# Performance work log

Measured on AMD Instinct MI355X. Metric: run time of the kernel, lower is better.

The kernel has to match this reference:

```python
"""Hybrid diffusion / flow-matching backbone: DEPTH layers over latent tokens with an un-noised context prefix.

Inputs:
  x      (BATCH, SEQ, D_MODEL)     noisy latent tokens (flattened grid, row = t // GRID_W, col = t % GRID_W)
  c      (BATCH, D_MODEL)          timestep + pooled-condition vector (adaLN for latent tokens)
  ctx    (BATCH, CTX_LEN, D_MODEL) context tokens (no positions)
  c_ctx  (D_MODEL,)                learned constant modulation vector for context tokens
  plus per-layer weights (stacked over even / odd layers).
Even layers: grouped-query attention (qk-RMSNorm, 2-D axial rotary) || multi-head latent attention,
  one combined input projection, SiLU gate path, concatenated heads, one output projection.
Odd layers: bidirectional order-2 Hyena gated long convolution with SiLU gate path.
Output: (BATCH, SEQ, D_MODEL) latent stream after the final RMSNorm.
"""
import math
import jax, jax.numpy as jnp
from jax import lax

D_MODEL = 1024
BATCH = 8
SEQ = 4096
DEPTH = 2

CTX_LEN = 256
GRID_W = 64
Q_BLOCK = 128
ROPE_BASE = 10000.0
EPS = 1e-6

GQA_HEADS = 8
GQA_KV_HEADS = 2
GQA_HEAD_DIM = 64
MLA_HEADS = 8
MLA_Q_RANK = 256
MLA_KV_RANK = 128
MLA_NOPE_DIM = 64
MLA_ROPE_DIM = 32
MLA_V_DIM = 64
ATTN_WIDTH = GQA_HEADS * GQA_HEAD_DIM + MLA_HEADS * MLA_V_DIM
ATTN_SPLITS = (GQA_HEADS * GQA_HEAD_DIM, GQA_KV_HEADS * GQA_HEAD_DIM, GQA_KV_HEADS * GQA_HEAD_DIM,
               MLA_Q_RANK, MLA_KV_RANK, MLA_ROPE_DIM, ATTN_WIDTH)
ATTN_IN = (GQA_HEADS + 2 * GQA_KV_HEADS) * GQA_HEAD_DIM + MLA_Q_RANK + MLA_KV_RANK + MLA_ROPE_DIM + ATTN_WIDTH
HY_WIDTH = D_MODEL
HY_ORDER = 2
HY_SHORT = 3
HY_BANDS = 16
HY_EMB = 1 + 2 * HY_BANDS
HY_FFN = 64
HY_FAST_DECAY = 0.3
HY_SLOW_DECAY = 1.5
HY_DECAY_TARGET = 1e-2


def _f32(a):
    return a.astype(jnp.float32)


def split_cols(p, sizes):
    out, start = [], 0
    for n in sizes:
        out.append(p[..., start:start + n])
        start += n
    return out


def rms_norm(x, w):
    xf = _f32(x)
    y = xf * lax.rsqrt(jnp.mean(xf * xf, axis=-1, keepdims=True) + EPS)
    return (y * _f32(w)).astype(x.dtype)


def modulate(x, norm_w, shift, scale):
    return rms_norm(x, norm_w) * (1 + scale) + shift


def axial_rope_tables(n_tokens, rot_dim):
    n_rows = n_tokens // GRID_W
    rows = jnp.repeat(jnp.arange(n_rows, dtype=jnp.int32), GRID_W)
    cols = jnp.tile(jnp.arange(GRID_W, dtype=jnp.int32), n_rows)
    quarter = rot_dim // 4
    inv_freq = ROPE_BASE ** (-jnp.arange(quarter, dtype=jnp.float32) / quarter)
    ang_r = _f32(rows)[:, None] * inv_freq
    ang_c = _f32(cols)[:, None] * inv_freq
    return (jnp.cos(ang_r), jnp.sin(ang_r), jnp.cos(ang_c), jnp.sin(ang_c))


def rotate_pairs(x, cos, sin):
    a, b = jnp.split(x, 2, axis=-1)
    return jnp.concatenate([a * cos - b * sin, b * cos + a * sin], axis=-1)


def apply_axial_rope(x, tables):
    cr, sr, cc, sc = (t[:, None, :].astype(x.dtype) for t in tables)
    xr, xc = jnp.split(x, 2, axis=-1)
    return jnp.concatenate([rotate_pairs(xr, cr, sr), rotate_pairs(xc, cc, sc)], axis=-1)


def block_attention(q, k, v, scale):
    B, Lq, Hkv, G, d = q.shape
    nb = Lq // Q_BLOCK
    kf, vf = _f32(k), _f32(v)
    qb = jnp.moveaxis(q.reshape(B, nb, Q_BLOCK, Hkv, G, d), 1, 0)

    def one_block(qi):
        s = jnp.einsum("bqhgd,bkhd->bhgqk", _f32(qi), kf) * scale
        p = jax.nn.softmax(s, axis=-1)
        return jnp.einsum("bhgqk,bkhe->bqhge", p, vf)

    o = lax.map(one_block, qb)
    return jnp.moveaxis(o, 0, 1).reshape(B, Lq, Hkv * G, v.shape[-1]).astype(v.dtype)


def attn_project(h, w_in, q_norm_w, k_norm_w, cq_norm_w, ckv_norm_w, w_uq, w_ukv, rope_a, rope_m):
    B, L, _ = h.shape
    q_a, k_a, v_a, c_q, c_kv, k_pe, gate = split_cols(h @ w_in, ATTN_SPLITS)
    q_a = rms_norm(q_a.reshape(B, L, GQA_HEADS, GQA_HEAD_DIM), q_norm_w)
    k_a = rms_norm(k_a.reshape(B, L, GQA_KV_HEADS, GQA_HEAD_DIM), k_norm_w)
    v_a = v_a.reshape(B, L, GQA_KV_HEADS, GQA_HEAD_DIM)
    q_m = (rms_norm(c_q, cq_norm_w) @ w_uq).reshape(B, L, MLA_HEADS, MLA_NOPE_DIM + MLA_ROPE_DIM)
    kv_m = (rms_norm(c_kv, ckv_norm_w) @ w_ukv).reshape(B, L, MLA_HEADS, MLA_NOPE_DIM + MLA_V_DIM)
    q_nope, q_pe = q_m[..., :MLA_NOPE_DIM], q_m[..., MLA_NOPE_DIM:]
    k_nope, v_m = kv_m[..., :MLA_NOPE_DIM], kv_m[..., MLA_NOPE_DIM:]
    k_pe = k_pe.reshape(B, L, 1, MLA_ROPE_DIM)
    if rope_a is not None:
        q_a = apply_axial_rope(q_a, rope_a)
        k_a = apply_axial_rope(k_a, rope_a)
        q_pe = apply_axial_rope(q_pe, rope_m)
        k_pe = apply_axial_rope(k_pe, rope_m)
    q_m = jnp.concatenate([q_nope, q_pe], axis=-1)
    k_m = jnp.concatenate([k_nope, jnp.broadcast_to(k_pe, (B, L, MLA_HEADS, MLA_ROPE_DIM))], axis=-1)
    return q_a, k_a, v_a, q_m, k_m, v_m, gate


def attn_mixer(h_lat, h_ctx, w_in, q_norm_w, k_norm_w, cq_norm_w, ckv_norm_w, w_uq, w_ukv, w_out, with_ctx_out):
    L = h_lat.shape[1]
    rope_a = axial_rope_tables(L, GQA_HEAD_DIM)
    rope_m = axial_rope_tables(L, MLA_ROPE_DIM)
    lq_a, lk_a, lv_a, lq_m, lk_m, lv_m, l_gate = attn_project(
        h_lat, w_in, q_norm_w, k_norm_w, cq_norm_w, ckv_norm_w, w_uq, w_ukv, rope_a, rope_m)
    cq_a, ck_a, cv_a, cq_m, ck_m, cv_m, c_gate = attn_project(
        h_ctx, w_in, q_norm_w, k_norm_w, cq_norm_w, ckv_norm_w, w_uq, w_ukv, None, None)

    def mix(q_a, q_m, gate, k_a, v_a, k_m, v_m):
        B, Lq = q_a.shape[:2]
        o_a = block_attention(q_a.reshape(B, Lq, GQA_KV_HEADS, GQA_HEADS // GQA_KV_HEADS, GQA_HEAD_DIM),
                              k_a, v_a, GQA_HEAD_DIM ** -0.5)
        o_m = block_attention(q_m[:, :, :, None, :], k_m, v_m, (MLA_NOPE_DIM + MLA_ROPE_DIM) ** -0.5)
        o = jnp.concatenate([o_a.reshape(B, Lq, -1), o_m.reshape(B, Lq, -1)], axis=-1)
        return (o * jax.nn.silu(gate)) @ w_out

    y_lat = mix(lq_a, lq_m, l_gate,
                jnp.concatenate([ck_a, lk_a], axis=1), jnp.concatenate([cv_a, lv_a], axis=1),
                jnp.concatenate([ck_m, lk_m], axis=1), jnp.concatenate([cv_m, lv_m], axis=1))
    y_ctx = mix(cq_a, cq_m, c_gate, ck_a, cv_a, ck_m, cv_m) if with_ctx_out else None
    return y_lat, y_ctx


def hyena_filters(L, w1, b1, w2, b2, w3, b3, freq):
    t = jnp.linspace(0.0, 1.0, L, dtype=jnp.float32)[:, None]
    w = (2.0 * math.pi / L) * jnp.arange(L, dtype=jnp.float32)[:, None]
    bands = jnp.linspace(1e-4, HY_BANDS - 1, HY_BANDS, dtype=jnp.float32)
    emb = jnp.concatenate([t, jnp.cos(w * bands), -jnp.sin(w * bands)], axis=-1)
    hid = jnp.sin(_f32(freq) * (emb @ _f32(w1) + _f32(b1)))
    hid = jnp.sin(_f32(freq) * (hid @ _f32(w2) + _f32(b2)))
    h = (hid @ _f32(w3) + _f32(b3)).reshape(L, HY_ORDER, 2, HY_WIDTH)
    max_decay = math.log(HY_DECAY_TARGET) / HY_FAST_DECAY
    min_decay = math.log(HY_DECAY_TARGET) / HY_SLOW_DECAY
    deltas = jnp.linspace(min_decay, max_decay, HY_WIDTH, dtype=jnp.float32)
    h = h * jnp.exp(-t * jnp.abs(deltas))[:, None, None, :]
    fwd, bwd = h[:, :, 0], h[:, :, 1]
    kern = jnp.concatenate([fwd, jnp.zeros((1, HY_ORDER, HY_WIDTH), jnp.float32), bwd[:0:-1]], axis=0)
    kern = kern / jnp.sum(jnp.abs(kern), axis=0, keepdims=True)
    return jnp.fft.rfft(kern, axis=0)


def long_conv(u, k_f, skip):
    L = u.shape[1]
    uf = _f32(u)
    y = jnp.fft.irfft(jnp.fft.rfft(uf, n=2 * L, axis=1) * k_f, n=2 * L, axis=1)[:, :L]
    return (y + uf * _f32(skip)).astype(u.dtype)


def short_conv(u, w, b):
    L = u.shape[1]
    pad = HY_SHORT // 2
    up = jnp.pad(u, ((0, 0), (pad, pad), (0, 0)))
    return sum(up[:, j:j + L] * w[j] for j in range(HY_SHORT)) + b


def hyena_mixer(h, w_in, conv_w, conv_b, f_w1, f_b1, f_w2, f_b2, f_w3, f_b3, freq, skip, w_out):
    L = h.shape[1]
    p = h @ w_in
    u = short_conv(p[..., :(HY_ORDER + 1) * HY_WIDTH], conv_w, conv_b)
    gate = p[..., (HY_ORDER + 1) * HY_WIDTH:]
    parts = jnp.split(u, HY_ORDER + 1, axis=-1)
    k_f = hyena_filters(L, f_w1, f_b1, f_w2, f_b2, f_w3, f_b3, freq)
    z = parts[0]
    for o in range(HY_ORDER):
        z = parts[o + 1] * long_conv(z, k_f[:, o], skip[o])
    return (z * jax.nn.silu(gate)) @ w_out


def setup_inputs(seed: int = 0) -> dict:
    key = jax.random.key(seed)
    ks = jax.random.split(key, 32)
    n_attn = (DEPTH + 1) // 2
    n_hy = DEPTH // 2
    f32 = jnp.float32

    def nrm(k, shape, fan_in):
        return jax.random.normal(k, shape, f32) * fan_in ** -0.5

    def gain(k, shape):
        return 1.0 + 0.05 * jax.random.normal(k, shape, f32)

    def small(k, shape, s=0.02):
        return s * jax.random.normal(k, shape, f32)

    return {
        "x": jax.random.normal(ks[0], (BATCH, SEQ, D_MODEL), f32),
        "c": jax.random.normal(ks[1], (BATCH, D_MODEL), f32),
        "ctx": jax.random.normal(ks[2], (BATCH, CTX_LEN, D_MODEL), f32),
        "c_ctx": jax.random.normal(ks[3], (D_MODEL,), f32),
        "ada_w": nrm(ks[4], (DEPTH, D_MODEL, 3 * D_MODEL), D_MODEL),
        "ada_b": small(ks[5], (DEPTH, 3 * D_MODEL)),
        "norm_w": gain(ks[6], (DEPTH, D_MODEL)),
        "attn_w_in": nrm(ks[7], (n_attn, D_MODEL, ATTN_IN), D_MODEL),
        "attn_q_norm": gain(ks[8], (n_attn, GQA_HEAD_DIM)),
        "attn_k_norm": gain(ks[9], (n_attn, GQA_HEAD_DIM)),
        "mla_q_norm": gain(ks[10], (n_attn, MLA_Q_RANK)),
        "mla_kv_norm": gain(ks[11], (n_attn, MLA_KV_RANK)),
        "mla_w_uq": nrm(ks[12], (n_attn, MLA_Q_RANK, MLA_HEADS * (MLA_NOPE_DIM + MLA_ROPE_DIM)), MLA_Q_RANK),
        "mla_w_ukv": nrm(ks[13], (n_attn, MLA_KV_RANK, MLA_HEADS * (MLA_NOPE_DIM + MLA_V_DIM)), MLA_KV_RANK),
        "attn_w_out": nrm(ks[14], (n_attn, ATTN_WIDTH, D_MODEL), ATTN_WIDTH),
        "hy_w_in": nrm(ks[15], (n_hy, D_MODEL, (HY_ORDER + 2) * HY_WIDTH), D_MODEL),
        "hy_conv_w": nrm(ks[16], (n_hy, HY_SHORT, (HY_ORDER + 1) * HY_WIDTH), HY_SHORT),
        "hy_conv_b": small(ks[17], (n_hy, (HY_ORDER + 1) * HY_WIDTH)),
        "hy_ffn_w1": nrm(ks[18], (n_hy, HY_EMB, HY_FFN), HY_EMB),
        "hy_ffn_b1": small(ks[19], (n_hy, HY_FFN), 0.1),
        "hy_ffn_w2": nrm(ks[20], (n_hy, HY_FFN, HY_FFN), HY_FFN),
        "hy_ffn_b2": small(ks[21], (n_hy, HY_FFN), 0.1),
        "hy_ffn_w3": nrm(ks[22], (n_hy, HY_FFN, HY_ORDER * 2 * HY_WIDTH), HY_FFN),
        "hy_ffn_b3": small(ks[23], (n_hy, HY_ORDER * 2 * HY_WIDTH), 0.1),
        "hy_freq": gain(ks[24], (n_hy, HY_FFN)),
        "hy_skip": small(ks[25], (n_hy, HY_ORDER, HY_WIDTH), 0.1),
        "hy_w_out": nrm(ks[26], (n_hy, HY_WIDTH, D_MODEL), HY_WIDTH),
        "final_norm_w": gain(ks[27], (D_MODEL,)),
    }


def reference(x, c, ctx, c_ctx, ada_w, ada_b, norm_w, attn_w_in, attn_q_norm, attn_k_norm,
              mla_q_norm, mla_kv_norm, mla_w_uq, mla_w_ukv, attn_w_out, hy_w_in, hy_conv_w, hy_conv_b,
              hy_ffn_w1, hy_ffn_b1, hy_ffn_w2, hy_ffn_b2, hy_ffn_w3, hy_ffn_b3, hy_freq, hy_skip,
              hy_w_out, final_norm_w):
    last_attn = (DEPTH - 1) - ((DEPTH - 1) % 2)
    s_lat = jax.nn.silu(c)
    s_ctx = jax.nn.silu(c_ctx)
    x_lat, x_ctx = x, ctx
    for i in range(DEPTH):
        j = i // 2
        ctx_update = i < last_attn
        shift, scale, gate = jnp.split(s_lat @ ada_w[i] + ada_b[i], 3, axis=-1)
        h_lat = modulate(x_lat, norm_w[i], shift[:, None], scale[:, None])
        need_ctx = (i % 2 == 0) or ctx_update
        if need_ctx:
            shift_c, scale_c, gate_c = jnp.split(s_ctx @ ada_w[i] + ada_b[i], 3, axis=-1)
            h_ctx = modulate(x_ctx, norm_w[i], shift_c, scale_c)
        if i % 2 == 0:
            y_lat, y_ctx = attn_mixer(h_lat, h_ctx, attn_w_in[j], attn_q_norm[j], attn_k_norm[j],
                                      mla_q_norm[j], mla_kv_norm[j], mla_w_uq[j], mla_w_ukv[j],
                                      attn_w_out[j], ctx_update)
        else:
            hy_args = (hy_w_in[j], hy_conv_w[j], hy_conv_b[j], hy_ffn_w1[j], hy_ffn_b1[j], hy_ffn_w2[j],
                       hy_ffn_b2[j], hy_ffn_w3[j], hy_ffn_b3[j], hy_freq[j], hy_skip[j], hy_w_out[j])
            y_lat = hyena_mixer(h_lat, *hy_args)
            y_ctx = hyena_mixer(h_ctx, *hy_args) if ctx_update else None
        x_lat = x_lat + gate[:, None] * y_lat
        if ctx_update:
            x_ctx = x_ctx + gate_c * y_ctx
    return rms_norm(x_lat, final_norm_w)
```

## Files before the change

kernel.hip:

```cpp
#include <hip/hip_runtime.h>
#include <hip/hip_cooperative_groups.h>
#include <cstdio>
#include <cstdint>
namespace cg = cooperative_groups;

#ifndef MK_LAUNCHES
#define MK_LAUNCHES 1
#endif

#ifndef PROBE_REPEAT
#define PROBE_REPEAT -1
#endif
#ifndef DBG_SKIP
#define DBG_SKIP 0
#endif
#define DEV __device__ __forceinline__
typedef unsigned short bf16_t;
typedef short bf16x8 __attribute__((ext_vector_type(8)));
typedef short s16x4 __attribute__((ext_vector_type(4)));
typedef float f32x16 __attribute__((ext_vector_type(16)));
typedef float f32x4 __attribute__((ext_vector_type(4)));
typedef float f32x2 __attribute__((ext_vector_type(2)));
typedef unsigned u32x4 __attribute__((ext_vector_type(4)));
typedef unsigned u32x2 __attribute__((ext_vector_type(2)));
typedef __bf16 bf16x2_t __attribute__((ext_vector_type(2)));
#define LAS __attribute__((address_space(3)))

constexpr int NB = 8, SEQ = 4096, DM = 1024, CTXL = 256, LK = SEQ + CTXL;
constexpr int NTOK = NB * SEQ, NCTX = NB * CTXL, NALL = NTOK + NCTX;
constexpr int AIN = 2208, AINP = 2304;
constexpr float EPS = 1e-6f;
constexpr float LOG2E = 1.4426950408889634f;
constexpr float QSC_A = 0.125f * LOG2E;
constexpr float QSC_M = 0.10206207261596575f * LOG2E;

constexpr size_t MiB = 1ull << 20;
constexpr size_t WS_WIN = 0;
constexpr size_t WS_WUQ = 5 * MiB;
constexpr size_t WS_WUKV = 6 * MiB;
constexpr size_t WS_WOUT = 7 * MiB;
constexpr size_t WS_HWIN = 9 * MiB;
constexpr size_t WS_HWOUT = 17 * MiB;
constexpr size_t WS_W3 = 19 * MiB;
constexpr size_t WS_HID2 = 20 * MiB;
constexpr size_t WS_MOD0 = 21 * MiB;
constexpr size_t WS_MOD1 = WS_MOD0 + 9 * 3072 * 4;
constexpr size_t WS_SSUM = WS_MOD1 + 8 * 3072 * 4;
constexpr size_t WS_ROPE = WS_SSUM + 2048 * 4;
constexpr size_t WS_GR = 22 * MiB;
constexpr size_t WS_H0 = 64 * MiB;
constexpr size_t WS_PRAW = 136 * MiB;
constexpr size_t WS_QA = 297 * MiB;
constexpr size_t WS_KA = 329 * MiB;
constexpr size_t WS_VA = 338 * MiB;
constexpr size_t WS_CQN = 347 * MiB;
constexpr size_t WS_CKVN = 363 * MiB;
constexpr size_t WS_G = 372 * MiB;
constexpr size_t WS_QM = 64 * MiB;
constexpr size_t WS_KM = 136 * MiB;
constexpr size_t WS_VM = 190 * MiB;
constexpr size_t WS_OG = 226 * MiB;
constexpr size_t WS_H1 = 436 * MiB;
constexpr size_t WS_PT = 64 * MiB;
constexpr size_t WS_OG2 = 320 * MiB;
constexpr size_t WS_CTL = 500 * MiB;
constexpr size_t CTL_BYTES = 16384;
constexpr size_t WS_END = 500 * MiB + CTL_BYTES;
constexpr size_t WS2_KM = 436 * MiB;
constexpr size_t WS2_VM = 190 * MiB;
constexpr size_t WS2_OG = 226 * MiB;

constexpr int LDS_BYTES = 150 * 1024;

DEV float bf2f(bf16_t v) { return __uint_as_float(((unsigned)v) << 16); }
DEV unsigned pk2(float lo, float hi) { f32x2 v = {lo, hi}; bf16x2_t b = __builtin_convertvector(v, bf16x2_t); return __builtin_bit_cast(unsigned, b); }
DEV bf16_t f2bf(float f) { return (bf16_t)(pk2(f, 0.f) & 0xffffu); }
DEV float lo_bf(unsigned w) { return __uint_as_float(w << 16); }
DEV float hi_bf(unsigned w) { return __uint_as_float(w & 0xffff0000u); }
DEV int crow(int r, int hi) { return (r & 3) + 8 * (r >> 2) + 4 * hi; }
DEV float silu(float v) { return v / (1.f + __expf(-v)); }
DEV void unpack8(const u32x4 w, float* v) { v[0] = lo_bf(w.x); v[1] = hi_bf(w.x); v[2] = lo_bf(w.y); v[3] = hi_bf(w.y); v[4] = lo_bf(w.z); v[5] = hi_bf(w.z); v[6] = lo_bf(w.w); v[7] = hi_bf(w.w); }
DEV u32x4 pack8(const float* v) { u32x4 w; w.x = pk2(v[0], v[1]); w.y = pk2(v[2], v[3]); w.z = pk2(v[4], v[5]); w.w = pk2(v[6], v[7]); return w; }

DEV float wave_sum(float v) {
#pragma unroll
    for (int o = 1; o < 64; o <<= 1) v += __shfl_xor(v, o);
    return v;
}
struct Params {
    const float *x, *c, *ctx, *c_ctx, *ada_w, *ada_b, *norm_w, *w_in, *q_norm, *k_norm, *cq_norm, *ckv_norm, *w_uq, *w_ukv, *w_out,
        *hy_w_in, *conv_w, *conv_b, *f_w1, *f_b1, *f_w2, *f_b2, *f_w3, *f_b3, *freq, *skip, *hy_w_out, *final_w;
    float* out; char* ws; int ph_lo, ph_hi;
};

constexpr int G_RS = 144;
constexpr int G_RB = 256 * G_RS, G_CB = 128 * G_RS, G_STAGE = G_RB + G_CB;
constexpr int T_RS = 576;

template <bool TR, class Epi>
DEV void gemm_tile(char* lds, const bf16_t* __restrict__ R, size_t ldr, const bf16_t* __restrict__ C, size_t ldc, int K, const Epi& epi, int ti0, int tj0) {
    const int tid = threadIdx.x, lane = tid & 63, wid = tid >> 6;
    const int wi = wid >> 1, wj = wid & 1, l31 = lane & 31, hi = lane >> 5;
    f32x16 acc[2][2];
#pragma unroll
    for (int a = 0; a < 2; ++a)
#pragma unroll
        for (int b = 0; b < 2; ++b)
#pragma unroll
            for (int r = 0; r < 16; ++r) acc[a][b][r] = 0.f;
    u32x4 rrX[4], rcX[2], rrY[4], rcY[2];
    const bf16_t* Rp; const bf16_t* Cp; int rl_off, cl_off;
    if (TR) { const int c = tid & 31, kr = tid >> 5; Rp = R + (size_t)kr * ldr + c * 8; rl_off = kr * T_RS + c * 16; }
    else { const int lr = tid >> 3, lc = tid & 7; Rp = R + (size_t)lr * ldr + lc * 8; rl_off = lr * G_RS + lc * 16; }
    { const int lr = tid >> 3, lc = tid & 7; Cp = C + (size_t)lr * ldc + lc * 8; cl_off = lr * G_RS + lc * 16; }
    const int nk = K / 64;
    int ra_off[2], cb_off[2];
#pragma unroll
    for (int t = 0; t < 2; ++t) {
        if (TR) { const int g1 = (lane >> 4) & 1, q = (lane & 15) >> 2, p = lane & 3; ra_off[t] = (8 * hi + q) * T_RS + (wi * 64 + t * 32 + 16 * g1 + 4 * p) * 2; }
        else ra_off[t] = (wi * 64 + t * 32 + l31) * G_RS + hi * 16;
        cb_off[t] = G_RB + (wj * 64 + t * 32 + l31) * G_RS + hi * 16;
    }
#define G_LOAD(kt, S) do { const int kk_ = (kt) < nk ? (kt) : nk - 1; \
        if (TR) { _Pragma("unroll") for (int p = 0; p < 4; ++p) rr##S[p] = *(const u32x4*)(Rp + ((size_t)kk_ * 64 + 16 * p) * ldr); } \
        else { _Pragma("unroll") for (int p = 0; p < 4; ++p) rr##S[p] = *(const u32x4*)(Rp + (size_t)(64 * p) * ldr + kk_ * 64); } \
        _Pragma("unroll") for (int p = 0; p < 2; ++p) rc##S[p] = *(const u32x4*)(Cp + (size_t)(64 * p) * ldc + kk_ * 64); } while (0)
#define G_STORE(buf, S) do { char* b_ = lds + (buf) * G_STAGE; \
        if (TR) { _Pragma("unroll") for (int p = 0; p < 4; ++p) *(u32x4*)(b_ + rl_off + 16 * p * T_RS) = rr##S[p]; } \
        else { _Pragma("unroll") for (int p = 0; p < 4; ++p) *(u32x4*)(b_ + rl_off + 64 * p * G_RS) = rr##S[p]; } \
        _Pragma("unroll") for (int p = 0; p < 2; ++p) *(u32x4*)(b_ + G_RB + cl_off + 64 * p * G_RS) = rc##S[p]; } while (0)
#define G_COMPUTE(buf) do { const char* b_ = lds + (buf) * G_STAGE; \
        _Pragma("unroll") for (int ks = 0; ks < 4; ++ks) { bf16x8 fa[2], fb[2]; \
            _Pragma("unroll") for (int t = 0; t < 2; ++t) { \
                if (TR) { \
                    const s16x4 lo = __builtin_bit_cast(s16x4, __builtin_amdgcn_ds_read_tr16_b64_v4i16((LAS s16x4*)(b_ + ra_off[t] + ks * 16 * T_RS))); \
                    const s16x4 hh = __builtin_bit_cast(s16x4, __builtin_amdgcn_ds_read_tr16_b64_v4i16((LAS s16x4*)(b_ + ra_off[t] + (ks * 16 + 4) * T_RS))); \
                    fa[t] = (bf16x8){lo[0], lo[1], lo[2], lo[3], hh[0], hh[1], hh[2], hh[3]}; \
                } else fa[t] = *(const bf16x8*)(b_ + ra_off[t] + ks * 32); \
                fb[t] = *(const bf16x8*)(b_ + cb_off[t] + ks * 32); } \
            _Pragma("unroll") for (int a = 0; a < 2; ++a) _Pragma("unroll") for (int b = 0; b < 2; ++b) acc[a][b] = __builtin_amdgcn_mfma_f32_32x32x16_bf16(fa[a], fb[b], acc[a][b], 0, 0, 0); } } while (0)
    G_LOAD(0, X); G_LOAD(1, Y); G_STORE(0, X);
    __syncthreads();
    for (int kt = 0; kt < nk; kt += 2) {
        G_LOAD(kt + 2, X);
        G_COMPUTE(0);
        G_STORE(1, Y);
        __syncthreads();
        if (kt + 1 >= nk) break;
        G_LOAD(kt + 3, Y);
        G_COMPUTE(1);
        G_STORE(0, X);
        __syncthreads();
    }
#undef G_LOAD
#undef G_STORE
#undef G_COMPUTE
#pragma unroll
    for (int a = 0; a < 2; ++a)
#pragma unroll
        for (int b = 0; b < 2; ++b) epi(ti0 + wi * 64 + a * 32, tj0 + wj * 64 + b * 32, acc[a][b], l31, hi);
}

template <bool TR, class Epi>
DEV void gemm_phase(char* lds, const bf16_t* R, size_t ldr, const bf16_t* C, size_t ldc, int nI, int nJ, int K, const Epi& epi) {
    const int tI = nI / 256, tJ = nJ / 128, nt = tI * tJ;
    for (int t = blockIdx.x; t < nt; t += gridDim.x) {
        const int ti = t / tJ, tj = t % tJ;
        gemm_tile<TR, Epi>(lds, R + (size_t)ti * 256 * ldr, ldr, C + (size_t)tj * 128 * ldc, ldc, K, epi, ti * 256, tj * 128);
    }
}

struct EpiRaw {
    bf16_t* O; size_t ld;
    DEV void operator()(int i0, int j0, const f32x16& a, int l31, int hi) const {
#pragma unroll
        for (int r = 0; r < 16; ++r) O[(size_t)(i0 + crow(r, hi)) * ld + j0 + l31] = f2bf(a[r]);
    }
};
struct EpiUq {
    bf16_t* QM; const float* cos32; const float* sin32;
    DEV void operator()(int i0, int j0, const f32x16& a, int l31, int hi) const {
        const bool pe = (j0 % 96) == 64;
        const int fi = l31 & 7; const bool colang = (l31 & 16) != 0; const bool bpart = (l31 & 8) != 0;
#pragma unroll
        for (int r = 0; r < 16; ++r) {
            const int tok = i0 + crow(r, hi); float v = a[r];
            const float o = __shfl_xor(v, 8);
            if (pe) { const int l = tok & (SEQ - 1); const int pos = colang ? (l & 63) : (l >> 6);
                const float cs = cos32[pos * 8 + fi], sn = sin32[pos * 8 + fi];
                v = bpart ? (v * cs + o * sn) : (v * cs - o * sn); }
            QM[(size_t)tok * 768 + j0 + l31] = f2bf(v * QSC_M);
        }
    }
};
struct EpiUkv {
    bf16_t* KM; bf16_t* VM;
    DEV void operator()(int i0, int j0, const f32x16& a, int l31, int hi) const {
        const int h = j0 >> 7, e = (j0 & 127) + l31;
#pragma unroll
        for (int r = 0; r < 16; ++r) { const size_t row = (size_t)(i0 + crow(r, hi));
            if (e < 64) KM[row * 768 + h * 96 + e] = f2bf(a[r]); else VM[row * 512 + h * 64 + (e - 64)] = f2bf(a[r]); }
    }
};
struct EpiRes {
    const float* base; float* out; const float* mod; float gmul;
    DEV void operator()(int i0, int j0, const f32x16& a, int l31, int hi) const {
        const int b = i0 >> 12; const float g = mod[b * 3072 + 2048 + j0 + l31] * gmul;
#pragma unroll
        for (int h8 = 0; h8 < 2; ++h8) { float bv[8];
#pragma unroll
            for (int r = 0; r < 8; ++r) bv[r] = base[(size_t)(i0 + crow(8 * h8 + r, hi)) * DM + j0 + l31];
#pragma unroll
            for (int r = 0; r < 8; ++r) out[(size_t)(i0 + crow(8 * h8 + r, hi)) * DM + j0 + l31] = bv[r] + g * a[8 * h8 + r]; }
    }
};
struct EpiPT {
    bf16_t* PT;
    DEV void operator()(int i0, int j0, const f32x16& a, int l31, int hi) const {
        const int b = j0 >> 12, l = (j0 & 4095) + l31;
#pragma unroll
        for (int r = 0; r < 16; ++r) PT[((size_t)(b * 4096 + i0 + crow(r, hi))) * 4096 + l] = f2bf(a[r]);
    }
};
struct EpiFilt {
    bf16_t* GR; const float* b3;
    DEV void operator()(int i0, int j0, const f32x16& a, int l31, int hi) const {
        const int t = j0 + l31; const float tn = (float)t * (1.0f / 4095.0f);
        const float dmin = -3.0701134573253945f, dmax = -15.350567286626973f;
#pragma unroll
        for (int r = 0; r < 16; ++r) {
            const int n = i0 + crow(r, hi); const int c = n & 1023, od = n >> 10, o = od >> 1, dir = od & 1;
            const float delta = fabsf(dmin + (float)c * ((dmax - dmin) / 1023.0f));
            const float v = (a[r] + b3[n]) * __expf(-tn * delta);
            bf16_t* g = GR + ((size_t)(o * 1024 + c)) * 8192;
            if (dir == 0) g[4096 - t] = f2bf(v);
            else { if (t == 0) g[0] = 0; else g[4096 + t] = f2bf(v); }
        }
    }
};
DEV void filt_sums(const Params& p) {
    const int wid = threadIdx.x >> 6, lane = threadIdx.x & 63; bf16_t* GR = (bf16_t*)(p.ws + WS_GR); float* ssum = (float*)(p.ws + WS_SSUM);
    for (int row = blockIdx.x * 8 + wid; row < 2048; row += gridDim.x * 8) {
        bf16_t* g = GR + (size_t)row * 8192; float s = 0.f;
        u32x4 w[16];
#pragma unroll
        for (int j = 0; j < 16; ++j) w[j] = *(const u32x4*)(g + (j * 64 + lane) * 8);
#pragma unroll
        for (int j = 0; j < 16; ++j) { float v[8]; unpack8(w[j], v);
            if (j == 0 && lane == 0) v[0] = 0.f;
#pragma unroll
            for (int e = 0; e < 8; ++e) s += fabsf(v[e]); }
        s = wave_sum(s);
        if (lane == 0) ssum[row] = s;
    }
}

namespace pg8 {
#define PG8_LAS __attribute__((address_space(3)))
typedef short bf16x8 __attribute__((ext_vector_type(8)));
typedef float f32x4 __attribute__((ext_vector_type(4)));
typedef unsigned u32x4 __attribute__((ext_vector_type(4)));
constexpr int BM = 256, BK = 64, HALF = 128, HTB = HALF * BK * 2  , STAGE_BYTES = 8 * HTB, NXCD = 8, WGM = 8;

__host__ __device__ __forceinline__ int lds_byte(int r, int c) { const int st = (r >> 4) * 2 + (c >> 5), rr = r & 15, cc = c & 31, ob = rr * 64 + cc * 2; return st * 1024 + (ob ^ (((ob >> 9) & 1) << 5)); }
__host__ __device__ __forceinline__ void stage_rc(int b, int& R, int& C) { const int st = b / 1024, sb = b % 1024, swz = sb ^ (((sb >> 9) & 1) << 5); R = (st >> 1) * 16 + swz / 64; C = (st & 1) * 32 + (swz % 64) / 2; }
__host__ __device__ __forceinline__ int perm32(int rho) { const int n = rho >> 4, i = rho & 15; return 8 * (i >> 2) + 4 * n + (i & 3); }

struct Unit { int pm, pn; };
struct Gemm { const bf16_t* A; const bf16_t* Bt; int M, N, K; };

struct StaticOrder {
    int nM, nN, nwg, G, c;
    __host__ __device__ void init(int M, int N, int G_, int c_) { nM = M / BM; nN = N / BM; nwg = nM * nN; G = G_; c = c_; }
    __host__ __device__ bool next(int i, Unit& u) const {
        const long L = (long)i * G + c; if (L >= nwg) return false;
        int wgid = (int)L; { const int q = nwg / NXCD, r = nwg % NXCD, xcd = wgid % NXCD, off = wgid / NXCD; wgid = (xcd < r ? xcd * (q + 1) : r * (q + 1) + (xcd - r) * q) + off; }
        const int nig = WGM * nN, gid = wgid / nig, fm = gid * WGM, gsz = (nM - fm) < WGM ? (nM - fm) : WGM;
        u.pm = fm + ((wgid % nig) % gsz); u.pn = (wgid % nig) / gsz; return true;
    }
    __device__ __forceinline__ void a_ready(const Unit&) const {}
    __device__ __forceinline__ void done(const Unit&) const {}
};

__device__ __forceinline__ unsigned cvt_pk_bf16(float lo, float hi) { unsigned r; asm volatile("v_cvt_pk_bf16_f32 %0, %1, %2" : "=v"(r) : "v"(lo), "v"(hi)); return r; }
typedef float f32x2 __attribute__((ext_vector_type(2)));

struct EpiBf16 {
    static constexpr bool PERM = true, AFTER_DRAIN = false;
    bf16_t* O; size_t ldc; int split_cols; size_t split_stride;
    __device__ __forceinline__ void operator()(const f32x4 (&acc)[2][2][4][2], const Unit& u, int wr, int wc, int fr, int fq) const {
        const int row0 = u.pm * BM + wr * 64 + fr; int colt = u.pn * BM; bf16_t* base = O;
        if (split_cols) { const int t = colt / split_cols; base += (size_t)t * split_stride; colt -= t * split_cols; }
        const int col0 = colt + wc * 32 + 8 * fq;
#pragma unroll
        for (int ai = 0; ai < 2; ++ai)
#pragma unroll
            for (int m = 0; m < 4; ++m) { bf16_t* rowp = base + (size_t)(row0 + ai * HALF + m * 16) * ldc + col0;
#pragma unroll
                for (int bj = 0; bj < 2; ++bj) { const f32x4 v0 = acc[ai][bj][m][0], v1 = acc[ai][bj][m][1];
                    u32x4 w; w.x = cvt_pk_bf16(v0[0], v0[1]); w.y = cvt_pk_bf16(v0[2], v0[3]); w.z = cvt_pk_bf16(v1[0], v1[1]); w.w = cvt_pk_bf16(v1[2], v1[3]);
                    *(u32x4*)(rowp + bj * HALF) = w; } }
    }
};
struct EpiResF32 {
    static constexpr bool PERM = false, AFTER_DRAIN = false;
    const float* base; float* out; const float* mod; float gmul;
    __device__ __forceinline__ void operator()(const f32x4 (&acc)[2][2][4][2], const Unit& u, int wr, int wc, int fr, int fq) const {
        const int row0 = u.pm * BM + wr * 64 + fr, col0 = u.pn * BM + wc * 32 + 4 * fq, b = (u.pm * BM) >> 12;
        f32x4 g[2][2];
#pragma unroll
        for (int bj = 0; bj < 2; ++bj)
#pragma unroll
            for (int n = 0; n < 2; ++n) g[bj][n] = *(const f32x4*)(mod + b * 3072 + 2048 + col0 + bj * HALF + n * 16) * gmul;
#pragma unroll
        for (int ai = 0; ai < 2; ++ai) {
            f32x4 pre[4][2][2];
#pragma unroll
            for (int m = 0; m < 4; ++m) { const size_t off = (size_t)(row0 + ai * HALF + m * 16) * 1024 + col0;
#pragma unroll
                for (int bj = 0; bj < 2; ++bj)
#pragma unroll
                    for (int n = 0; n < 2; ++n) pre[m][bj][n] = *(const f32x4*)(base + off + bj * HALF + n * 16); }
#pragma unroll
            for (int m = 0; m < 4; ++m) { const size_t off = (size_t)(row0 + ai * HALF + m * 16) * 1024 + col0;
#pragma unroll
                for (int bj = 0; bj < 2; ++bj)
#pragma unroll
                    for (int n = 0; n < 2; ++n) *(f32x4*)(out + off + bj * HALF + n * 16) = pre[m][bj][n] + g[bj][n] * acc[ai][bj][m][n]; }
        }
    }
};
template <class Epi, class Sched, bool ALIGN_EPI = false, bool SP2 = false>
__device__ __forceinline__ void gemm_phase(PG8_LAS unsigned char* lds, const Gemm g, const Sched& S, const Epi& E) {
    const int tid = threadIdx.x, wid = __builtin_amdgcn_readfirstlane(tid >> 6), lane = tid & 63, wr = wid >> 2, wc = wid & 3, fr = lane & 15, fq = lane >> 4;
    const int K = g.K, nt = K / BK;
    unsigned voffA[2], voffB[2];
#pragma unroll
    for (int i = 0; i < 2; ++i) { int R, C; stage_rc(tid * 16 + i * 8192, R, C); const int Rb = Epi::PERM ? ((R & ~31) + perm32(R & 31)) : R;
        voffA[i] = (unsigned)(R * K + C) * 2u; voffB[i] = (unsigned)(Rb * K + C) * 2u; }
    const size_t kstep = (size_t)(BK * 2);
    const size_t hstep = (size_t)HALF * K * 2;
    const size_t tstep = 2 * hstep;
    const unsigned ldsw = (unsigned)wid * 1024u;
    const int aoff = lds_byte(wr * 64 + fr, fq * 8), boff = lds_byte(wc * 32 + fr, fq * 8);
#define PG8_SA(b, h) (((b) * 2 + (h)) * HTB)
#define PG8_SB(b, h) ((4 + (b) * 2 + (h)) * HTB)
#define PG8_STAGE(bufoff, gbase, voff) do { _Pragma("unroll") for (int _i = 0; _i < 2; ++_i) \
        __builtin_amdgcn_global_load_lds((const unsigned*)((const char*)(gbase) + (voff)[_i]), (PG8_LAS unsigned*)(lds + (bufoff) + ldsw + _i * 8192), 16, 0, 0); } while (0)
#define PG8_LDA(dst, b, h) do { _Pragma("unroll") for (int m = 0; m < 4; ++m) _Pragma("unroll") for (int k = 0; k < 2; ++k) dst[m][k] = *(const PG8_LAS bf16x8*)(lds + PG8_SA(b, h) + aoff + m * 2048 + k * 1024); } while (0)
#define PG8_LDB(dst, b, h) do { _Pragma("unroll") for (int n = 0; n < 2; ++n) _Pragma("unroll") for (int k = 0; k < 2; ++k) dst[n][k] = *(const PG8_LAS bf16x8*)(lds + PG8_SB(b, h) + boff + n * 2048 + k * 1024); } while (0)
#define PG8_MMA(ai, bj, At, Bt) do { __builtin_amdgcn_s_setprio(1); _Pragma("unroll") for (int m = 0; m < 4; ++m) _Pragma("unroll") for (int n = 0; n < 2; ++n) _Pragma("unroll") for (int k = 0; k < 2; ++k) \
        acc[ai][bj][m][n] = __builtin_amdgcn_mfma_f32_16x16x32_bf16(Bt[n][k], At[m][k], acc[ai][bj][m][n], 0, 0, 0); __builtin_amdgcn_s_setprio(0); } while (0)
#define PG8_WAIT_V(n) asm volatile("s_waitcnt vmcnt(" #n ")" ::: "memory")
#define PG8_WAIT_L(n) asm volatile("s_waitcnt lgkmcnt(" #n ")" ::: "memory")
#define PG8_BAR __builtin_amdgcn_s_barrier()
#define PG8_SCHED __builtin_amdgcn_sched_barrier(0)
    Unit cur, nxt; int ui = 0;
    if (!S.next(0, cur)) return;
    f32x4 acc[2][2][4][2];
#pragma unroll
    for (int a = 0; a < 2; ++a)
#pragma unroll
        for (int b = 0; b < 2; ++b)
#pragma unroll
            for (int m = 0; m < 4; ++m)
#pragma unroll
                for (int n = 0; n < 2; ++n) acc[a][b][m][n] = (f32x4){0.f, 0.f, 0.f, 0.f};
    bf16x8 At[4][2], B0[2][2], B1[2][2];
    const char* cA = (const char*)g.A + (size_t)cur.pm * tstep; const char* cB = (const char*)g.Bt + (size_t)cur.pn * tstep;
    S.a_ready(cur);
    if constexpr (SP2) {
        PG8_STAGE(PG8_SB(0, 0), cB, voffB); PG8_STAGE(PG8_SB(0, 1), cB + hstep, voffB); PG8_STAGE(PG8_SA(0, 0), cA, voffA); PG8_STAGE(PG8_SA(0, 1), cA + hstep, voffA);
        if (wr == 1) PG8_BAR;
        PG8_WAIT_V(2); PG8_BAR;
        PG8_STAGE(PG8_SB(1, 0), cB + kstep, voffB); PG8_STAGE(PG8_SA(1, 0), cA + kstep, voffA); PG8_STAGE(PG8_SB(1, 1), cB + hstep + kstep, voffB);
        PG8_WAIT_V(6); PG8_BAR;
    } else {
        PG8_STAGE(PG8_SB(0, 0), cB, voffB); PG8_STAGE(PG8_SA(0, 0), cA, voffA); PG8_STAGE(PG8_SB(0, 1), cB + hstep, voffB); PG8_STAGE(PG8_SA(0, 1), cA + hstep, voffA);
        if (wr == 1) PG8_BAR;
        PG8_WAIT_V(4); PG8_BAR;
        PG8_STAGE(PG8_SB(1, 0), cB + kstep, voffB); PG8_STAGE(PG8_SA(1, 0), cA + kstep, voffA); PG8_STAGE(PG8_SB(1, 1), cB + hstep + kstep, voffB);
        PG8_WAIT_V(6); PG8_BAR;
    }
    for (;;) {
        const bool has_next = S.next(ui + 1, nxt);
        const char* nA = has_next ? (const char*)g.A + (size_t)nxt.pm * tstep : cA; const char* nB = has_next ? (const char*)g.Bt + (size_t)nxt.pn * tstep : cB;
        for (int t = 0; t < nt; t += 2) {
            const bool last = (t == nt - 2);
            const char* a1 = cA + (size_t)(t + 1) * kstep;
            const char* a2 = last ? nA : cA + (size_t)(t + 2) * kstep; const char* b2 = last ? nB : cB + (size_t)(t + 2) * kstep;
            const char* a3 = a2 + kstep; const char* b3 = b2 + kstep;
            if (last && has_next) S.a_ready(nxt);
            if constexpr (SP2) {
            PG8_LDB(B0, 0, 0); PG8_LDB(B1, 0, 1); PG8_SCHED; PG8_LDA(At, 0, 0); PG8_STAGE(PG8_SA(1, 1), a1 + hstep, voffA);
            PG8_WAIT_V(8); PG8_WAIT_L(0); PG8_BAR; PG8_MMA(0, 0, At, B0); PG8_MMA(0, 1, At, B1); PG8_BAR; PG8_SCHED;
            PG8_LDA(At, 0, 1); PG8_STAGE(PG8_SB(0, 0), b2, voffB); PG8_STAGE(PG8_SB(0, 1), b2 + hstep, voffB); PG8_STAGE(PG8_SA(0, 0), a2, voffA);
            PG8_WAIT_V(8); PG8_WAIT_L(0); PG8_BAR; PG8_MMA(1, 0, At, B0); PG8_MMA(1, 1, At, B1); PG8_BAR; PG8_SCHED;
            PG8_LDB(B0, 1, 0); PG8_LDB(B1, 1, 1); PG8_SCHED; PG8_LDA(At, 1, 0); PG8_STAGE(PG8_SA(0, 1), a2 + hstep, voffA);
            PG8_WAIT_V(8); PG8_WAIT_L(0); PG8_BAR; PG8_MMA(0, 0, At, B0); PG8_MMA(0, 1, At, B1); PG8_BAR; PG8_SCHED;
            PG8_LDA(At, 1, 1); PG8_STAGE(PG8_SB(1, 0), b3, voffB); PG8_STAGE(PG8_SB(1, 1), b3 + hstep, voffB); PG8_STAGE(PG8_SA(1, 0), a3, voffA);
            PG8_WAIT_V(8); PG8_WAIT_L(0); PG8_BAR; PG8_MMA(1, 0, At, B0); PG8_MMA(1, 1, At, B1); PG8_BAR; PG8_SCHED;
            } else {
            PG8_LDB(B0, 0, 0); PG8_SCHED; PG8_LDA(At, 0, 0); PG8_STAGE(PG8_SA(1, 1), a1 + hstep, voffA);
            PG8_WAIT_L(8); PG8_BAR; PG8_WAIT_L(0); PG8_MMA(0, 0, At, B0); PG8_BAR; PG8_SCHED;
            PG8_LDB(B1, 0, 1); PG8_STAGE(PG8_SB(0, 0), b2, voffB);
            PG8_BAR; PG8_WAIT_L(0); PG8_MMA(0, 1, At, B1); PG8_BAR;
            PG8_LDA(At, 0, 1); PG8_STAGE(PG8_SA(0, 0), a2, voffA);
            PG8_BAR; PG8_WAIT_L(0); PG8_MMA(1, 0, At, B0); PG8_BAR; PG8_SCHED;
            PG8_STAGE(PG8_SB(0, 1), b2 + hstep, voffB);
            PG8_WAIT_V(6); PG8_BAR; PG8_MMA(1, 1, At, B1); PG8_BAR;
            PG8_LDB(B0, 1, 0); PG8_SCHED; PG8_LDA(At, 1, 0); PG8_STAGE(PG8_SA(0, 1), a2 + hstep, voffA);
            PG8_WAIT_L(8); PG8_BAR; PG8_WAIT_L(0); PG8_MMA(0, 0, At, B0); PG8_BAR; PG8_SCHED;
            PG8_LDB(B1, 1, 1); PG8_STAGE(PG8_SB(1, 0), b3, voffB);
            PG8_BAR; PG8_WAIT_L(0); PG8_MMA(0, 1, At, B1); PG8_BAR;
            PG8_LDA(At, 1, 1); PG8_STAGE(PG8_SA(1, 0), a3, voffA);
            PG8_BAR; PG8_WAIT_L(0); PG8_MMA(1, 0, At, B0); PG8_BAR; PG8_SCHED;
            PG8_STAGE(PG8_SB(1, 1), b3 + hstep, voffB);
            PG8_WAIT_V(6); PG8_BAR; PG8_MMA(1, 1, At, B1); PG8_BAR;
            }
        }
        if constexpr (ALIGN_EPI) { if (wr == 0) PG8_BAR; }
        if constexpr (!Epi::AFTER_DRAIN) { E(acc, cur, wr, wc, fr, fq); S.done(cur); }
        if (!has_next) break;
#pragma unroll
        for (int a = 0; a < 2; ++a)
#pragma unroll
            for (int b = 0; b < 2; ++b)
#pragma unroll
                for (int m = 0; m < 4; ++m)
#pragma unroll
                    for (int n = 0; n < 2; ++n) acc[a][b][m][n] = (f32x4){0.f, 0.f, 0.f, 0.f};
        cur = nxt; cA = nA; cB = nB; ++ui;
        if constexpr (ALIGN_EPI) { if (wr == 1) PG8_BAR; }
    }
    PG8_WAIT_V(0);
    if constexpr (!ALIGN_EPI) { if (wr == 0) PG8_BAR; }
    PG8_BAR;
    if constexpr (Epi::AFTER_DRAIN) { E.fused(acc, cur, wr, wc, fr, fq, lds, wid, lane); S.done(cur); }
#undef PG8_SA
#undef PG8_SB
#undef PG8_STAGE
#undef PG8_LDA
#undef PG8_LDB
#undef PG8_MMA
#undef PG8_WAIT_V
#undef PG8_WAIT_L
#undef PG8_BAR
#undef PG8_SCHED
}
}

DEV void transpose_item(char* lds, const float* W, int K, int N, int Npad, bf16_t* WT, int item) {
    float* tile = (float*)lds;
    const int nb = Npad / 64, kb = item / nb, nbi = item % nb, k0 = kb * 64, n0 = nbi * 64;
    const int tid = threadIdx.x;
    { const int kk = tid >> 4, n4 = (tid & 15) * 4;
#pragma unroll
        for (int p = 0; p < 2; ++p) { f32x4 v = {0.f, 0.f, 0.f, 0.f}; if (n0 + n4 < N) v = *(const f32x4*)(W + (size_t)(k0 + kk + 32 * p) * N + n0 + n4);
            float* d = tile + (kk + 32 * p) * 65 + n4; d[0] = v.x; d[1] = v.y; d[2] = v.z; d[3] = v.w; } }
    __syncthreads();
    { const int n = tid >> 3, kc = tid & 7; float v[8];
#pragma unroll
        for (int j = 0; j < 8; ++j) v[j] = tile[(kc * 8 + j) * 65 + n];
        *(u32x4*)(WT + (size_t)(n0 + n) * K + k0 + kc * 8) = pack8(v); }
    __syncthreads();
}

DEV void mod_item(char* lds, const Params& p, int item) {
    const int layer = item / 96, n0 = (item % 96) * 32, tid = threadIdx.x;
    float* s = (float*)lds;
    float* red = s + 9 * 1024;
    for (int i = tid; i < 9 * 1024; i += 512) { const int v = i >> 10, k = i & 1023; const float cv = (v < 8) ? p.c[v * 1024 + k] : p.c_ctx[k]; s[i] = silu(cv); }
    __syncthreads();
    const int kc = tid >> 5, n = tid & 31; const float* W = p.ada_w + (size_t)layer * DM * 3072 + n0 + n;
    float acc[9];
#pragma unroll
    for (int v = 0; v < 9; ++v) acc[v] = 0.f;
#pragma unroll 8
    for (int kk = 0; kk < 64; ++kk) { const int k = kc * 64 + kk; const float w = W[(size_t)k * 3072];
#pragma unroll
        for (int v = 0; v < 9; ++v) acc[v] += s[v * 1024 + k] * w; }
#pragma unroll
    for (int v = 0; v < 9; ++v) red[(kc * 9 + v) * 32 + n] = acc[v];
    __syncthreads();
    if (tid < 9 * 32) { const int v = tid >> 5, nn = tid & 31; float t = 0.f;
#pragma unroll
        for (int k2 = 0; k2 < 16; ++k2) t += red[(k2 * 9 + v) * 32 + nn];
        t += p.ada_b[layer * 3072 + n0 + nn];
        if (layer == 0) ((float*)(p.ws + WS_MOD0))[v * 3072 + n0 + nn] = t;
        else if (v < 8) ((float*)(p.ws + WS_MOD1))[v * 3072 + n0 + nn] = t; }
    __syncthreads();
}

DEV void hid2_row(char* lds, const Params& p, int t, int wid, int lane) {
    float* sc = (float*)lds + wid * 128;
    const float tn = (float)t * (1.0f / 4095.0f);
    const float w = (float)(2.0 * 3.14159265358979323846 / 4096.0) * (float)t;
    float e = 0.f;
    if (lane == 0) e = tn;
    else if (lane <= 32) { const int k = (lane - 1) & 15; const float band = 1e-4f + (float)k * ((15.0f - 1e-4f) / 15.0f); const float ang = w * band; e = (lane <= 16) ? cosf(ang) : -sinf(ang); }
    sc[lane] = e;
    asm volatile("s_waitcnt lgkmcnt(0)" ::: "memory");
    float a = p.f_b1[lane];
    for (int i = 0; i < 33; ++i) a += sc[i] * p.f_w1[i * 64 + lane];
    const float fr = p.freq[lane];
    const float h1 = sinf(fr * a);
    sc[64 + lane] = h1;
    asm volatile("s_waitcnt lgkmcnt(0)" ::: "memory");
    float a2 = p.f_b2[lane];
    for (int i = 0; i < 64; ++i) a2 += sc[64 + i] * p.f_w2[i * 64 + lane];
    const float h2 = sinf(fr * a2);
    ((bf16_t*)(p.ws + WS_HID2))[t * 64 + lane] = f2bf(h2);
    asm volatile("s_waitcnt lgkmcnt(0)" ::: "memory");
}

DEV void phase_prep(char* lds, const Params& p) {
    const int tid = threadIdx.x, wid = tid >> 6, lane = tid & 63;
    { const int gt = blockIdx.x * 512 + tid;
        if (gt < 2048) ((float*)(p.ws + WS_SSUM))[gt] = 0.f;
        float* rp = (float*)(p.ws + WS_ROPE);
        if (gt < 1024) { const int pos = gt >> 4, i = gt & 15; const float inv = exp2f(-(float)i * (13.287712379549449f / 16.0f)); const float ang = (float)pos * inv; rp[gt] = cosf(ang); rp[1024 + gt] = sinf(ang); }
        if (gt < 512) { const int pos = gt >> 3, i = gt & 7; const float inv = exp2f(-(float)i * (13.287712379549449f / 8.0f)); const float ang = (float)pos * inv; rp[2048 + gt] = cosf(ang); rp[2560 + gt] = sinf(ang); } }
    for (int it = blockIdx.x; it < 192; it += gridDim.x) mod_item(lds, p, it);
    for (int t = blockIdx.x * 8 + wid; t < 4096; t += gridDim.x * 8) hid2_row(lds, p, t, wid, lane);
    __syncthreads();
    constexpr int I_WIN = 16 * 36, I_UQ = 4 * 12, I_UKV = 2 * 16, I_WO = 256, I_HIN = 16 * 64, I_HO = 256, I_W3 = 64;
    constexpr int NIT = I_WIN + I_UQ + I_UKV + I_WO + I_HIN + I_HO + I_W3;
    for (int it = blockIdx.x; it < NIT; it += gridDim.x) {
        int r = it;
        if (r < I_WIN) { transpose_item(lds, p.w_in, 1024, AIN, AINP, (bf16_t*)(p.ws + WS_WIN), r); continue; } r -= I_WIN;
        if (r < I_UQ) { transpose_item(lds, p.w_uq, 256, 768, 768, (bf16_t*)(p.ws + WS_WUQ), r); continue; } r -= I_UQ;
        if (r < I_UKV) { transpose_item(lds, p.w_ukv, 128, 1024, 1024, (bf16_t*)(p.ws + WS_WUKV), r); continue; } r -= I_UKV;
        if (r < I_WO) { transpose_item(lds, p.w_out, 1024, 1024, 1024, (bf16_t*)(p.ws + WS_WOUT), r); continue; } r -= I_WO;
        if (r < I_HIN) { transpose_item(lds, p.hy_w_in, 1024, 4096, 4096, (bf16_t*)(p.ws + WS_HWIN), r); continue; } r -= I_HIN;
        if (r < I_HO) { transpose_item(lds, p.hy_w_out, 1024, 1024, 1024, (bf16_t*)(p.ws + WS_HWOUT), r); continue; } r -= I_HO;
        transpose_item(lds, p.f_w3, 64, 4096, 4096, (bf16_t*)(p.ws + WS_W3), r);
    }
}

DEV void modnorm_row(const float* xr, const float* nw, const float* shift, const float* scale, bf16_t* orow, int lane) {
    f32x4 v[4]; float s = 0.f;
#pragma unroll
    for (int j = 0; j < 4; ++j) { v[j] = *(const f32x4*)(xr + lane * 4 + 256 * j); s += v[j].x * v[j].x + v[j].y * v[j].y + v[j].z * v[j].z + v[j].w * v[j].w; }
    const float r = rsqrtf(wave_sum(s) * (1.0f / DM) + EPS);
#pragma unroll
    for (int j = 0; j < 4; ++j) { const int c0 = lane * 4 + 256 * j;
        const f32x4 w = *(const f32x4*)(nw + c0), sh = *(const f32x4*)(shift + c0), sc = *(const f32x4*)(scale + c0);
        const float o0 = v[j].x * r * w.x * (1.f + sc.x) + sh.x, o1 = v[j].y * r * w.y * (1.f + sc.y) + sh.y, o2 = v[j].z * r * w.z * (1.f + sc.z) + sh.z, o3 = v[j].w * r * w.w * (1.f + sc.w) + sh.w;
        u32x2 pk; pk.x = pk2(o0, o1); pk.y = pk2(o2, o3); *(u32x2*)(orow + c0) = pk; }
}

DEV void phase_norm0(const Params& p) {
    const int wid = threadIdx.x >> 6, lane = threadIdx.x & 63; const float* mod0 = (const float*)(p.ws + WS_MOD0); bf16_t* H0 = (bf16_t*)(p.ws + WS_H0);
    for (int row = blockIdx.x * 8 + wid; row < NALL; row += gridDim.x * 8) {
        const float* xr; int v;
        if (row < NTOK) { xr = p.x + (size_t)row * DM; v = row >> 12; } else { xr = p.ctx + (size_t)(row - NTOK) * DM; v = 8; }
        modnorm_row(xr, p.norm_w, mod0 + v * 3072, mod0 + v * 3072 + 1024, H0 + (size_t)row * DM, lane);
    }
}
DEV void phase_norm1(const Params& p) {
    const int wid = threadIdx.x >> 6, lane = threadIdx.x & 63; const float* mod1 = (const float*)(p.ws + WS_MOD1); bf16_t* H1 = (bf16_t*)(p.ws + WS_H1);
    for (int row = blockIdx.x * 8 + wid; row < NTOK; row += gridDim.x * 8) { const int v = row >> 12;
        modnorm_row(p.out + (size_t)row * DM, p.norm_w + DM, mod1 + v * 3072, mod1 + v * 3072 + 1024, H1 + (size_t)row * DM, lane); }
}
DEV void phase_final(const Params& p) {
    const int wid = threadIdx.x >> 6, lane = threadIdx.x & 63;
    for (int row = blockIdx.x * 8 + wid; row < NTOK; row += gridDim.x * 8) {
        float* xr = p.out + (size_t)row * DM; f32x4 v[4]; float s = 0.f;
#pragma unroll
        for (int j = 0; j < 4; ++j) { v[j] = *(const f32x4*)(xr + lane * 4 + 256 * j); s += v[j].x * v[j].x + v[j].y * v[j].y + v[j].z * v[j].z + v[j].w * v[j].w; }
        const float r = rsqrtf(wave_sum(s) * (1.0f / DM) + EPS);
#pragma unroll
        for (int j = 0; j < 4; ++j) { const int c0 = lane * 4 + 256 * j; const f32x4 w = *(const f32x4*)(p.final_w + c0);
            f32x4 o; o.x = v[j].x * r * w.x; o.y = v[j].y * r * w.y; o.z = v[j].z * r * w.z; o.w = v[j].w * r * w.w; *(f32x4*)(xr + c0) = o; }
    }
}

struct PostIn { u32x4 raw[5]; f32x4 c64[2], s64[2], c32[2], s32[2]; };
DEV void post_load(PostIn& I, const bf16_t* PRAW, const float* rp, int tok, int lane) {
    const bf16_t* pr = PRAW + (size_t)tok * AINP;
#pragma unroll
    for (int sgm = 0; sgm < 4; ++sgm) I.raw[sgm] = *(const u32x4*)(pr + 512 * sgm + lane * 8);
    I.raw[4] = *(const u32x4*)(pr + 2048 + (lane & 31) * 8);
    const int l = tok & 4095, prow = l >> 6, pcol = l & 63;
    const int k = lane & 7, posv = (k < 4) ? prow : pcol; const float* t64 = rp + posv * 16 + (k & 1) * 8;
    I.c64[0] = *(const f32x4*)t64; I.c64[1] = *(const f32x4*)(t64 + 4); I.s64[0] = *(const f32x4*)(t64 + 1024); I.s64[1] = *(const f32x4*)(t64 + 1028);
    const int k3 = lane & 3, posm = (k3 < 2) ? prow : pcol; const float* t32 = rp + 2048 + posm * 8;
    I.c32[0] = *(const f32x4*)t32; I.c32[1] = *(const f32x4*)(t32 + 4); I.s32[0] = *(const f32x4*)(t32 + 512); I.s32[1] = *(const f32x4*)(t32 + 516);
}
DEV void phase_post(const Params& p) {
    const int wid = threadIdx.x >> 6, lane = threadIdx.x & 63;
    const bf16_t* PRAW = (const bf16_t*)(p.ws + WS_PRAW);
    bf16_t* QA = (bf16_t*)(p.ws + WS_QA); bf16_t* KA = (bf16_t*)(p.ws + WS_KA); bf16_t* VA = (bf16_t*)(p.ws + WS_VA);
    bf16_t* CQN = (bf16_t*)(p.ws + WS_CQN); bf16_t* CKVN = (bf16_t*)(p.ws + WS_CKVN); bf16_t* G = (bf16_t*)(p.ws + WS_G); bf16_t* KM = (bf16_t*)(p.ws + WS2_KM);
    const float* rp = (const float*)(p.ws + WS_ROPE);
    float wq[8], wk[8], wcq[8], wckv[8];
    { const int k = lane & 7;
#pragma unroll
        for (int j = 0; j < 8; ++j) { wq[j] = p.q_norm[k * 8 + j]; wk[j] = p.k_norm[k * 8 + j]; wcq[j] = p.cq_norm[(lane & 31) * 8 + j]; wckv[j] = p.ckv_norm[(lane & 15) * 8 + j]; } }
    const int stride = gridDim.x * 8;
    int tok = blockIdx.x * 8 + wid;
    PostIn cur, nxt;
    if (tok < NALL) post_load(cur, PRAW, rp, tok, lane);
    for (; tok < NALL; tok += stride) {
        { const int tn = tok + stride < NALL ? tok + stride : tok; post_load(nxt, PRAW, rp, tn, lane); }
        const bool lat = tok < NTOK; int b, pos;
        if (lat) { b = tok >> 12; pos = CTXL + (tok & 4095); } else { const int j = tok - NTOK; b = j >> 8; pos = j & 255; }
        const size_t kvrow = (size_t)b * LK + pos;
        const float cs64[8] = {cur.c64[0].x, cur.c64[0].y, cur.c64[0].z, cur.c64[0].w, cur.c64[1].x, cur.c64[1].y, cur.c64[1].z, cur.c64[1].w};
        const float sn64[8] = {cur.s64[0].x, cur.s64[0].y, cur.s64[0].z, cur.s64[0].w, cur.s64[1].x, cur.s64[1].y, cur.s64[1].z, cur.s64[1].w};
        float v[8], o[8];
        if (lat) {
            unpack8(cur.raw[0], v);
            float ss = 0.f;
#pragma unroll
            for (int j = 0; j < 8; ++j) ss += v[j] * v[j];
            ss += __shfl_xor(ss, 1); ss += __shfl_xor(ss, 2); ss += __shfl_xor(ss, 4);
            const float r = rsqrtf(ss * (1.0f / 64.0f) + EPS); const int k = lane & 7;
#pragma unroll
            for (int j = 0; j < 8; ++j) v[j] = v[j] * r * wq[j];
#pragma unroll
            for (int j = 0; j < 8; ++j) { const float ot = __shfl_xor(v[j], 2);
                o[j] = ((k & 2) ? (v[j] * cs64[j] + ot * sn64[j]) : (v[j] * cs64[j] - ot * sn64[j])) * QSC_A; }
            *(u32x4*)(QA + (size_t)tok * 512 + lane * 8) = pack8(o);
        }
        {
            const u32x4 raw = cur.raw[1]; unpack8(raw, v);
            float ss = 0.f;
#pragma unroll
            for (int j = 0; j < 8; ++j) ss += v[j] * v[j];
            ss += __shfl_xor(ss, 1); ss += __shfl_xor(ss, 2); ss += __shfl_xor(ss, 4);
            const float s8 = ss;
            ss += __shfl_xor(ss, 8); ss += __shfl_xor(ss, 16);
            const float s32 = ss;
            float vn[8]; const int k = lane & 7;
            { const float r = rsqrtf(s8 * (1.0f / 64.0f) + EPS);
#pragma unroll
                for (int j = 0; j < 8; ++j) vn[j] = v[j] * r * wk[j]; }
#pragma unroll
            for (int j = 0; j < 8; ++j) { const float ot = __shfl_xor(vn[j], 2);
                o[j] = lat ? ((k & 2) ? (vn[j] * cs64[j] + ot * sn64[j]) : (vn[j] * cs64[j] - ot * sn64[j])) : vn[j]; }
            if (lane < 16) *(u32x4*)(KA + kvrow * 128 + lane * 8) = pack8(o);
            else if (lane < 32) *(u32x4*)(VA + kvrow * 128 + (lane - 16) * 8) = raw;
            else if (lat) { const float r = rsqrtf(s32 * (1.0f / 256.0f) + EPS); const int cb = (lane - 32) * 8;
#pragma unroll
                for (int j = 0; j < 8; ++j) o[j] = v[j] * r * wcq[j];
                *(u32x4*)(CQN + (size_t)tok * 256 + cb) = pack8(o); }
        }
        {
            unpack8(cur.raw[2], v);
            float ss = 0.f;
#pragma unroll
            for (int j = 0; j < 8; ++j) ss += v[j] * v[j];
            ss += __shfl_xor(ss, 1); ss += __shfl_xor(ss, 2); ss += __shfl_xor(ss, 4); ss += __shfl_xor(ss, 8);
            const int k = lane & 3;
            float oth[8];
#pragma unroll
            for (int j = 0; j < 8; ++j) oth[j] = __shfl_xor(v[j], 1);
            if (lane < 16) { const float r = rsqrtf(ss * (1.0f / 128.0f) + EPS);
#pragma unroll
                for (int j = 0; j < 8; ++j) o[j] = v[j] * r * wckv[j];
                *(u32x4*)(CKVN + kvrow * 128 + lane * 8) = pack8(o); }
            else if (lane < 20) {
                const float cs32[8] = {cur.c32[0].x, cur.c32[0].y, cur.c32[0].z, cur.c32[0].w, cur.c32[1].x, cur.c32[1].y, cur.c32[1].z, cur.c32[1].w};
                const float sn32[8] = {cur.s32[0].x, cur.s32[0].y, cur.s32[0].z, cur.s32[0].w, cur.s32[1].x, cur.s32[1].y, cur.s32[1].z, cur.s32[1].w};
#pragma unroll
                for (int j = 0; j < 8; ++j) o[j] = lat ? ((k & 1) ? (v[j] * cs32[j] + oth[j] * sn32[j]) : (v[j] * cs32[j] - oth[j] * sn32[j])) : v[j];
                const u32x4 w = pack8(o);
#pragma unroll
                for (int h = 0; h < 8; ++h) *(u32x4*)(KM + kvrow * 768 + h * 96 + 64 + k * 8) = w; }
            else if (lat) {
#pragma unroll
                for (int j = 0; j < 8; ++j) o[j] = silu(v[j]);
                *(u32x4*)(G + (size_t)tok * 1024 + (lane - 20) * 8) = pack8(o); }
        }
        if (lat) {
            unpack8(cur.raw[3], v);
#pragma unroll
            for (int j = 0; j < 8; ++j) o[j] = silu(v[j]);
            *(u32x4*)(G + (size_t)tok * 1024 + 352 + lane * 8) = pack8(o);
            if (lane < 20) { unpack8(cur.raw[4], v);
#pragma unroll
                for (int j = 0; j < 8; ++j) o[j] = silu(v[j]);
                *(u32x4*)(G + (size_t)tok * 1024 + 864 + lane * 8) = pack8(o); }
        }
        cur = nxt;
    }
}

template <int DQK>
DEV void attn_unit(char* lds, const bf16_t* __restrict__ Q, int ldq, int qcol, const bf16_t* __restrict__ Kp, int ldk, int kcol, const bf16_t* __restrict__ Vp, int ldv, int vcol,
                   const bf16_t* __restrict__ Gt, bf16_t* OG, int ocol, int b, int q0) {
    constexpr int KRS = (DQK + 8) * 2, KB = 64 * KRS, VRS = 192, VB = 64 * VRS, STG = KB + VB, NKS = DQK / 16, KCH = DQK / 8;
    const int tid = threadIdx.x, lane = tid & 63, wid = tid >> 6, l31 = lane & 31, hi = lane >> 5;
    bf16x8 qf[NKS];
    { const bf16_t* qp = Q + (size_t)(b * SEQ + q0 + wid * 32 + l31) * ldq + qcol + hi * 8;
#pragma unroll
        for (int ks = 0; ks < NKS; ++ks) qf[ks] = *(const bf16x8*)(qp + ks * 16); }
    const bf16_t* kbase = Kp + (size_t)b * LK * ldk + kcol; const bf16_t* vbase = Vp + (size_t)b * LK * ldv + vcol;
    const int kr0 = tid / KCH, kc0 = tid % KCH;
    const int kr1 = (tid + 512) / KCH, kc1 = (tid + 512) % KCH;
    const bool k2 = (KCH * 64 > 512) && (tid + 512 < KCH * 64);
    const int vr = tid >> 3, vc = tid & 7;
    u32x4 sk0, sk1, sv;
#define A_LOAD(t) do { const size_t kp_ = (size_t)(t) * 64; sk0 = *(const u32x4*)(kbase + (kp_ + kr0) * ldk + kc0 * 8); \
        if (k2) sk1 = *(const u32x4*)(kbase + (kp_ + kr1) * ldk + kc1 * 8); sv = *(const u32x4*)(vbase + (kp_ + vr) * ldv + vc * 8); } while (0)
#define A_STORE(buf) do { char* b_ = lds + (buf) * STG; *(u32x4*)(b_ + kr0 * KRS + kc0 * 16) = sk0; if (k2) *(u32x4*)(b_ + kr1 * KRS + kc1 * 16) = sk1; \
        *(u32x4*)(b_ + KB + vr * VRS + vc * 16) = sv; } while (0)
    f32x16 o0, o1;
#pragma unroll
    for (int r = 0; r < 16; ++r) { o0[r] = 0.f; o1[r] = 0.f; }
    float m_run = -1e30f, l_run = 0.f;
    const int g1 = (lane >> 4) & 1, tq = (lane & 15) >> 2, tp = lane & 3;
    const int vt_off = KB + (4 * hi + tq) * VRS + (16 * g1 + 4 * tp) * 2;
    const int kf_off = l31 * KRS + hi * 16;
    constexpr int NT = LK / 64;
    A_LOAD(0); A_STORE(0);
    __syncthreads();
    for (int t = 0; t < NT; ++t) {
        const bool more = (t + 1 < NT);
        if (more) A_LOAD(t + 1);
        const char* b_ = lds + (t & 1) * STG;
        f32x16 p0, p1;
#pragma unroll
        for (int r = 0; r < 16; ++r) { p0[r] = 0.f; p1[r] = 0.f; }
#pragma unroll
        for (int ks = 0; ks < NKS; ++ks) {
            const bf16x8 ka = *(const bf16x8*)(b_ + kf_off + ks * 32);
            const bf16x8 kb = *(const bf16x8*)(b_ + kf_off + 32 * KRS + ks * 32);
            p0 = __builtin_amdgcn_mfma_f32_32x32x16_bf16(ka, qf[ks], p0, 0, 0, 0);
            p1 = __builtin_amdgcn_mfma_f32_32x32x16_bf16(kb, qf[ks], p1, 0, 0, 0);
        }
        float mx = p0[0];
#pragma unroll
        for (int r = 1; r < 16; ++r) mx = fmaxf(mx, p0[r]);
#pragma unroll
        for (int r = 0; r < 16; ++r) mx = fmaxf(mx, p1[r]);
        mx = fmaxf(mx, __shfl_xor(mx, 32));
        const float m_new = fmaxf(m_run, mx);
        const float alpha = __builtin_amdgcn_exp2f(m_run - m_new);
        m_run = m_new;
        float ls = 0.f;
#pragma unroll
        for (int r = 0; r < 16; ++r) { p0[r] = __builtin_amdgcn_exp2f(p0[r] - m_new); p1[r] = __builtin_amdgcn_exp2f(p1[r] - m_new); ls += p0[r] + p1[r]; }
        l_run = l_run * alpha + ls;
#pragma unroll
        for (int r = 0; r < 16; ++r) { o0[r] *= alpha; o1[r] *= alpha; }
        u32x4 pw[4];
        pw[0] = (u32x4){pk2(p0[0], p0[1]), pk2(p0[2], p0[3]), pk2(p0[4], p0[5]), pk2(p0[6], p0[7])};
        pw[1] = (u32x4){pk2(p0[8], p0[9]), pk2(p0[10], p0[11]), pk2(p0[12], p0[13]), pk2(p0[14], p0[15])};
        pw[2] = (u32x4){pk2(p1[0], p1[1]), pk2(p1[2], p1[3]), pk2(p1[4], p1[5]), pk2(p1[6], p1[7])};
        pw[3] = (u32x4){pk2(p1[8], p1[9]), pk2(p1[10], p1[11]), pk2(p1[12], p1[13]), pk2(p1[14], p1[15])};
#pragma unroll
        for (int s = 0; s < 4; ++s) {
            const bf16x8 pb = __builtin_bit_cast(bf16x8, pw[s]);
#pragma unroll
            for (int dt = 0; dt < 2; ++dt) {
                const char* vp = b_ + vt_off + s * 16 * VRS + dt * 64;
                const s16x4 lo = __builtin_bit_cast(s16x4, __builtin_amdgcn_ds_read_tr16_b64_v4i16((LAS s16x4*)vp));
                const s16x4 hh = __builtin_bit_cast(s16x4, __builtin_amdgcn_ds_read_tr16_b64_v4i16((LAS s16x4*)(vp + 8 * VRS)));
                const bf16x8 vf = (bf16x8){lo[0], lo[1], lo[2], lo[3], hh[0], hh[1], hh[2], hh[3]};
                if (dt == 0) o0 = __builtin_amdgcn_mfma_f32_32x32x16_bf16(vf, pb, o0, 0, 0, 0);
                else o1 = __builtin_amdgcn_mfma_f32_32x32x16_bf16(vf, pb, o1, 0, 0, 0);
            }
        }
        if (more) A_STORE((t + 1) & 1);
        __syncthreads();
    }
#undef A_LOAD
#undef A_STORE
    const float lt = l_run + __shfl_xor(l_run, 32); const float inv = 1.0f / lt;
    const size_t tok = (size_t)(b * SEQ + q0 + wid * 32 + l31);
#pragma unroll
    for (int dt = 0; dt < 2; ++dt)
#pragma unroll
        for (int g = 0; g < 4; ++g) { const int d = 32 * dt + 8 * g + 4 * hi; const size_t off = tok * 1024 + ocol + d;
            const u32x2 gw = *(const u32x2*)(Gt + off);
            const f32x16& oo = dt ? o1 : o0;
            u32x2 w; w.x = pk2(oo[4 * g] * inv * lo_bf(gw.x), oo[4 * g + 1] * inv * hi_bf(gw.x)); w.y = pk2(oo[4 * g + 2] * inv * lo_bf(gw.y), oo[4 * g + 3] * inv * hi_bf(gw.y));
            *(u32x2*)(OG + off) = w; }
}

DEV float swapmax32(float v) { auto rr = __builtin_amdgcn_permlane32_swap(__float_as_uint(v), __float_as_uint(v), false, false); return fmaxf(__uint_as_float(rr[0]), __uint_as_float(rr[1])); }
DEV float swapsum32(float v) { auto rr = __builtin_amdgcn_permlane32_swap(__float_as_uint(v), __float_as_uint(v), false, false); return __uint_as_float(rr[0]) + __uint_as_float(rr[1]); }
template <int DQK>
DEV void attn_unit2(char* lds, const bf16_t* __restrict__ Q, int ldq, int qcol, const bf16_t* __restrict__ Kp, int ldk, int kcol, const bf16_t* __restrict__ Vp, int ldv, int vcol,
                    const bf16_t* __restrict__ Gt, bf16_t* OG, int ocol, int b, int q0) {
    constexpr int KRS = (DQK + 8) * 2, KB = 64 * KRS, VRS = 192, VB = 64 * VRS, NKS = DQK / 16, KCH = DQK / 8, VOFF = 2 * KB;
    constexpr float THR = 8.0f;
    constexpr int NT = LK / 64;
    const int tid = threadIdx.x, lane = tid & 63, wid = tid >> 6, l31 = lane & 31, hi = lane >> 5;
    bf16x8 qf[NKS];
    { const bf16_t* qp = Q + (size_t)(b * SEQ + q0 + wid * 32 + l31) * ldq + qcol + hi * 8;
#pragma unroll
        for (int ks = 0; ks < NKS; ++ks) qf[ks] = *(const bf16x8*)(qp + ks * 16); }
    const bf16_t* kbase = Kp + (size_t)b * LK * ldk + kcol; const bf16_t* vbase = Vp + (size_t)b * LK * ldv + vcol;
    constexpr bool K2 = (KCH * 64 > 512);
    const bool k2 = K2 && (tid + 512 < KCH * 64);
    const int kr0 = tid / KCH, kc0 = tid % KCH, kr1 = k2 ? (tid + 512) / KCH : kr0, kc1 = k2 ? (tid + 512) % KCH : kc0;
    const int vr = tid >> 3, vc = tid & 7;
    u32x4 skX0, skX1 = {0u, 0u, 0u, 0u}, svX, skY0, skY1 = {0u, 0u, 0u, 0u}, svY;
#define A_LOADK(t, S) do { const int tt_ = (t) < NT ? (t) : NT - 1; const size_t kp_ = (size_t)tt_ * 64; sk##S##0 = *(const u32x4*)(kbase + (kp_ + kr0) * ldk + kc0 * 8); if (K2) sk##S##1 = *(const u32x4*)(kbase + (kp_ + kr1) * ldk + kc1 * 8); } while (0)
#define A_LOADV(t, S) do { const int tt_ = (t) < NT ? (t) : NT - 1; sv##S = *(const u32x4*)(vbase + ((size_t)tt_ * 64 + vr) * ldv + vc * 8); } while (0)
#define A_STOREK(slot, S) do { char* b_ = lds + (slot) * KB; *(u32x4*)(b_ + kr0 * KRS + kc0 * 16) = sk##S##0; if (K2) *(u32x4*)(b_ + kr1 * KRS + kc1 * 16) = sk##S##1; } while (0)
#define A_STOREV(slot, S) do { *(u32x4*)(lds + VOFF + (slot) * VB + vr * VRS + vc * 16) = sv##S; } while (0)
    f32x16 o0, o1, negm;
#pragma unroll
    for (int r = 0; r < 16; ++r) { o0[r] = 0.f; o1[r] = 0.f; negm[r] = 0.f; }
    asm volatile("" : "+v"(negm));
    float mhat = 0.f, l_run = 0.f;
    const int g1 = (lane >> 4) & 1, tq = (lane & 15) >> 2, tp = lane & 3;
    const int vt_off = VOFF + (4 * hi + tq) * VRS + (16 * g1 + 4 * tp) * 2;
    const int kf_off = l31 * KRS + hi * 16;
#define A_QK(P0, P1, slot) do { const char* kb_ = lds + (slot) * KB + kf_off; \
        _Pragma("unroll") for (int ks = 0; ks < NKS; ++ks) { \
            const bf16x8 ka = *(const bf16x8*)(kb_ + ks * 32); const bf16x8 kb2 = *(const bf16x8*)(kb_ + 32 * KRS + ks * 32); \
            if (ks == 0) { P0 = __builtin_amdgcn_mfma_f32_32x32x16_bf16(ka, qf[0], negm, 0, 0, 0); P1 = __builtin_amdgcn_mfma_f32_32x32x16_bf16(kb2, qf[0], negm, 0, 0, 0); } \
            else { P0 = __builtin_amdgcn_mfma_f32_32x32x16_bf16(ka, qf[ks], P0, 0, 0, 0); P1 = __builtin_amdgcn_mfma_f32_32x32x16_bf16(kb2, qf[ks], P1, 0, 0, 0); } } } while (0)
    A_LOADK(0, X); A_LOADV(0, X); A_LOADK(1, Y); A_LOADV(1, Y); A_STOREK(0, X); A_STOREV(0, X); A_STOREK(1, Y);
    A_LOADK(2, Y);
    __syncthreads();
    f32x16 pA0, pA1, pB0, pB1;
#pragma unroll
    for (int r = 0; r < 16; ++r) { pB0[r] = 0.f; pB1[r] = 0.f; }
    A_QK(pA0, pA1, 0);
#define A_STEP(P0, P1, N0, N1, t, SL, SS) do { \
        A_LOADK((t) + 3, SL); A_LOADV((t) + 2, SL); \
        A_QK(N0, N1, ((t) + 1) & 1); \
        float a_ = fmaxf(fmaxf(P0[0], P0[1]), P1[0]), c_ = fmaxf(fmaxf(P0[2], P0[3]), P1[1]); a_ = fmaxf(fmaxf(a_, P1[2]), P1[3]); \
        _Pragma("unroll") for (int r = 4; r < 16; r += 4) { a_ = fmaxf(fmaxf(a_, P0[r]), P0[r + 1]); c_ = fmaxf(fmaxf(c_, P0[r + 2]), P0[r + 3]); a_ = fmaxf(fmaxf(a_, P1[r]), P1[r + 1]); c_ = fmaxf(fmaxf(c_, P1[r + 2]), P1[r + 3]); } \
        const float rm = swapmax32(fmaxf(a_, c_)); \
        if ((t) == 0 || __any(rm > THR)) { \
            const float dl = ((t) == 0) ? rm : fmaxf(rm, 0.f); mhat += dl; \
            _Pragma("unroll") for (int r = 0; r < 16; ++r) { P0[r] -= dl; P1[r] -= dl; N0[r] -= dl; N1[r] -= dl; } \
            if ((t) != 0) { const float f = __builtin_amdgcn_exp2f(-dl); l_run *= f; _Pragma("unroll") for (int r = 0; r < 16; ++r) { o0[r] *= f; o1[r] *= f; } } \
            _Pragma("unroll") for (int r = 0; r < 16; ++r) negm[r] = -mhat; asm volatile("" : "+v"(negm)); } \
        float ls = 0.f; \
        _Pragma("unroll") for (int r = 0; r < 16; ++r) { P0[r] = __builtin_amdgcn_exp2f(P0[r]); P1[r] = __builtin_amdgcn_exp2f(P1[r]); ls += P0[r] + P1[r]; } \
        l_run += ls; \
        u32x4 pw[4]; \
        pw[0] = (u32x4){pk2(P0[0], P0[1]), pk2(P0[2], P0[3]), pk2(P0[4], P0[5]), pk2(P0[6], P0[7])}; \
        pw[1] = (u32x4){pk2(P0[8], P0[9]), pk2(P0[10], P0[11]), pk2(P0[12], P0[13]), pk2(P0[14], P0[15])}; \
        pw[2] = (u32x4){pk2(P1[0], P1[1]), pk2(P1[2], P1[3]), pk2(P1[4], P1[5]), pk2(P1[6], P1[7])}; \
        pw[3] = (u32x4){pk2(P1[8], P1[9]), pk2(P1[10], P1[11]), pk2(P1[12], P1[13]), pk2(P1[14], P1[15])}; \
        { const char* vb_ = lds + ((t) & 1) * VB + vt_off; \
        _Pragma("unroll") for (int s = 0; s < 4; ++s) { const bf16x8 pb = __builtin_bit_cast(bf16x8, pw[s]); \
            _Pragma("unroll") for (int dt = 0; dt < 2; ++dt) { const char* vp = vb_ + s * 16 * VRS + dt * 64; \
                const s16x4 lo = __builtin_bit_cast(s16x4, __builtin_amdgcn_ds_read_tr16_b64_v4i16((LAS s16x4*)vp)); \
                const s16x4 hh = __builtin_bit_cast(s16x4, __builtin_amdgcn_ds_read_tr16_b64_v4i16((LAS s16x4*)(vp + 8 * VRS))); \
                const bf16x8 vf = (bf16x8){lo[0], lo[1], lo[2], lo[3], hh[0], hh[1], hh[2], hh[3]}; \
                if (dt == 0) o0 = __builtin_amdgcn_mfma_f32_32x32x16_bf16(vf, pb, o0, 0, 0, 0); else o1 = __builtin_amdgcn_mfma_f32_32x32x16_bf16(vf, pb, o1, 0, 0, 0); } } } \
        A_STOREK((t) & 1, SS); A_STOREV(((t) + 1) & 1, SS); \
        __syncthreads(); } while (0)
    for (int t = 0; t < NT; t += 2) {
        A_STEP(pA0, pA1, pB0, pB1, t, X, Y);
        A_STEP(pB0, pB1, pA0, pA1, t + 1, Y, X);
    }
#undef A_STEP
#undef A_QK
#undef A_LOADK
#undef A_LOADV
#undef A_STOREK
#undef A_STOREV
    const float inv = 1.0f / swapsum32(l_run);
    const size_t tok = (size_t)(b * SEQ + q0 + wid * 32 + l31);
#pragma unroll
    for (int dt = 0; dt < 2; ++dt)
#pragma unroll
        for (int g = 0; g < 4; ++g) { const int d = 32 * dt + 8 * g + 4 * hi; const size_t off = tok * 1024 + ocol + d;
            const u32x2 gw = *(const u32x2*)(Gt + off);
            const f32x16& oo = dt ? o1 : o0;
            u32x2 w; w.x = pk2(oo[4 * g] * inv * lo_bf(gw.x), oo[4 * g + 1] * inv * hi_bf(gw.x)); w.y = pk2(oo[4 * g + 2] * inv * lo_bf(gw.y), oo[4 * g + 3] * inv * hi_bf(gw.y));
            *(u32x2*)(OG + off) = w; }
}

DEV void phase_attn(char* lds, const Params& p) {
    const bf16_t* QA = (const bf16_t*)(p.ws + WS_QA); const bf16_t* KA = (const bf16_t*)(p.ws + WS_KA); const bf16_t* VA = (const bf16_t*)(p.ws + WS_VA);
    const bf16_t* QM = (const bf16_t*)(p.ws + WS_QM); const bf16_t* KM = (const bf16_t*)(p.ws + WS2_KM); const bf16_t* VM = (const bf16_t*)(p.ws + WS2_VM);
    const bf16_t* G = (const bf16_t*)(p.ws + WS_G); bf16_t* OG = (bf16_t*)(p.ws + WS2_OG);
    for (int u = blockIdx.x; u < 2048; u += gridDim.x) {
        const int type = u >> 10, rem = u & 1023, b = rem >> 7, h = (rem >> 4) & 7, qb = rem & 15;
        if (type == 0) attn_unit2<64>(lds, QA, 512, h * 64, KA, 128, (h >> 2) * 64, VA, 128, (h >> 2) * 64, G, OG, h * 64, b, qb * 256);
        else attn_unit2<96>(lds, QM, 768, h * 96, KM, 768, h * 96, VM, 512, h * 64, G, OG, 512 + h * 64, b, qb * 256);
    }
}

constexpr int CV_PADL = 192, CV_ROW = 4488, CV_RS = CV_ROW * 2;
constexpr int CV_UB = 8 * CV_RS;
constexpr int CV_FS = 16416;
DEV void conv_load_filter(char* lds, const bf16_t* gr) {
    const int tid = threadIdx.x;
#pragma unroll
    for (int rnd = 0; rnd < 2; ++rnd) {
        const int ch = tid + rnd * 512;
        const u32x4 a = *(const u32x4*)(gr + ch * 8);
        u32x4 bq = {0u, 0u, 0u, 0u}; if (ch + 1 < 1024) bq = *(const u32x4*)(gr + ch * 8 + 8);
        const unsigned w[8] = {a.x, a.y, a.z, a.w, bq.x, bq.y, bq.z, bq.w};
        char* f = lds + CV_UB + ch * 16;
        *(u32x4*)(f) = a;
        u32x4 c1, c2, c3;
        c1.x = __builtin_amdgcn_alignbit(w[1], w[0], 16); c1.y = __builtin_amdgcn_alignbit(w[2], w[1], 16); c1.z = __builtin_amdgcn_alignbit(w[3], w[2], 16); c1.w = __builtin_amdgcn_alignbit(w[4], w[3], 16);
        c2 = (u32x4){w[1], w[2], w[3], w[4]};
        c3.x = __builtin_amdgcn_alignbit(w[2], w[1], 16); c3.y = __builtin_amdgcn_alignbit(w[3], w[2], 16); c3.z = __builtin_amdgcn_alignbit(w[4], w[3], 16); c3.w = __builtin_amdgcn_alignbit(w[5], w[4], 16);
        *(u32x4*)(f + CV_FS) = c1; *(u32x4*)(f + 2 * CV_FS) = c2; *(u32x4*)(f + 3 * CV_FS) = c3;
    }
}
DEV void sconv4(const bf16_t* px, int t, float w0, float w1, float w2, float bias, float* u) {
    const u32x2 mid = *(const u32x2*)(px + t);
    const float pm = (t > 0) ? bf2f(px[t - 1]) : 0.f, pp = (t + 4 < SEQ) ? bf2f(px[t + 4]) : 0.f;
    const float q0 = lo_bf(mid.x), q1 = hi_bf(mid.x), q2 = lo_bf(mid.y), q3 = hi_bf(mid.y);
    u[0] = w0 * pm + w1 * q0 + w2 * q1 + bias; u[1] = w0 * q0 + w1 * q1 + w2 * q2 + bias; u[2] = w0 * q1 + w1 * q2 + w2 * q3 + bias; u[3] = w0 * q2 + w1 * q3 + w2 * pp + bias;
}
template <bool V0, bool V1>
DEV void conv_step(const char* lds, f32x16 (&acc)[2][2], const int (&a_off)[2], const int (&b_off)[2], int d) {
    bf16x8 fa[2][4];
#pragma unroll
    for (int mt = 0; mt < 2; ++mt)
#pragma unroll
        for (int ks = 0; ks < 4; ++ks) { const char* ap = lds + a_off[mt] - 128 * d + ks * 32;
            const u32x2 lo = *(const u32x2*)ap, hh = *(const u32x2*)(ap + 8);
            fa[mt][ks] = __builtin_bit_cast(bf16x8, (u32x4){lo.x, lo.y, hh.x, hh.y}); }
#pragma unroll
    for (int n = 0; n < 2; ++n) {
        if ((n == 0 && V0) || (n == 1 && V1)) {
#pragma unroll
            for (int ks = 0; ks < 4; ++ks) { const bf16x8 fb = *(const bf16x8*)(lds + b_off[n] - 128 * d + ks * 32);
#pragma unroll
                for (int mt = 0; mt < 2; ++mt) acc[n][mt] = __builtin_amdgcn_mfma_f32_32x32x16_bf16(fa[mt][ks], fb, acc[n][mt], 0, 0, 0); }
        }
    }
}
struct ConvFrags { bf16x8 a[6], b0[4], b1[4]; };
DEV void conv_load_frags(ConvFrags& F, const char* lds, int a_off0, int a_off0h, int b_off0, int b_off1, int d) {
#pragma unroll
    for (int j = 0; j < 6; ++j) { const u32x2 lo = *(const u32x2*)(lds + a_off0 - 128 * d + (j - 2) * 32), hh = *(const u32x2*)(lds + a_off0h - 128 * d + (j - 2) * 32);
        F.a[j] = __builtin_bit_cast(bf16x8, (u32x4){lo.x, lo.y, hh.x, hh.y}); }
#pragma unroll
    for (int ks = 0; ks < 4; ++ks) { F.b0[ks] = *(const bf16x8*)(lds + b_off0 - 128 * d + ks * 32); F.b1[ks] = *(const bf16x8*)(lds + b_off1 - 128 * d + ks * 32); }
}
DEV void conv_mfma_frags(const ConvFrags& F, f32x16 (&acc)[2][2]) {
#pragma unroll
    for (int ks = 0; ks < 4; ++ks) {
        acc[0][0] = __builtin_amdgcn_mfma_f32_32x32x16_bf16(F.a[ks + 2], F.b0[ks], acc[0][0], 0, 0, 0);
        acc[0][1] = __builtin_amdgcn_mfma_f32_32x32x16_bf16(F.a[ks], F.b0[ks], acc[0][1], 0, 0, 0);
        acc[1][0] = __builtin_amdgcn_mfma_f32_32x32x16_bf16(F.a[ks + 2], F.b1[ks], acc[1][0], 0, 0, 0);
        acc[1][1] = __builtin_amdgcn_mfma_f32_32x32x16_bf16(F.a[ks], F.b1[ks], acc[1][1], 0, 0, 0);
    }
}
DEV void conv_mfma_loop(const char* lds, f32x16 (&acc)[2][2], int wid, int lane) {
    const int l31 = lane & 31, hi = lane >> 5;
#pragma unroll
    for (int a = 0; a < 2; ++a)
#pragma unroll
        for (int b = 0; b < 2; ++b)
#pragma unroll
            for (int r = 0; r < 16; ++r) acc[a][b][r] = 0.f;
    int a_off[2];
#pragma unroll
    for (int mt = 0; mt < 2; ++mt) { const int r = l31 + 32 * mt, q = (4 - (r & 3)) & 3; a_off[mt] = CV_UB + q * CV_FS + (4096 - r - q + 8 * hi) * 2; }
    int b_off[2];
#pragma unroll
    for (int n = 0; n < 2; ++n) { const int nt = 2 * wid + n; b_off[n] = (l31 & 7) * CV_RS + (CV_PADL + 64 * (4 * nt + (l31 >> 3)) + 8 * hi) * 2; }
    const int dlo = 8 * wid - 63;
#pragma unroll
    for (int j = 0; j < 4; ++j) conv_step<true, false>(lds, acc, a_off, b_off, dlo + j);
    ConvFrags F0, F1; const int d0 = dlo + 4; int a_hi = a_off[0] + 8; asm volatile("" : "+v"(a_hi));
    conv_load_frags(F0, lds, a_off[0], a_hi, b_off[0], b_off[1], d0);
#pragma unroll 1
    for (int j = 0; j < 31; ++j) { const int d = d0 + 2 * j;
        conv_load_frags(F1, lds, a_off[0], a_hi, b_off[0], b_off[1], d + 1); __builtin_amdgcn_sched_barrier(0);
        conv_mfma_frags(F0, acc); __builtin_amdgcn_sched_barrier(0);
        conv_load_frags(F0, lds, a_off[0], a_hi, b_off[0], b_off[1], d + 2); __builtin_amdgcn_sched_barrier(0);
        conv_mfma_frags(F1, acc); __builtin_amdgcn_sched_barrier(0); }
    conv_mfma_frags(F0, acc);
#pragma unroll
    for (int j = 0; j < 4; ++j) conv_step<false, true>(lds, acc, a_off, b_off, dlo + 67 + j);
}
DEV void conv_unit(char* lds, const Params& p, int c) {
    const int tid = threadIdx.x, lane = tid & 63, wid = tid >> 6, l31 = lane & 31, hi = lane >> 5;
    const bf16_t* PT = (const bf16_t*)(p.ws + WS_PT); const bf16_t* GR = (const bf16_t*)(p.ws + WS_GR); const float* ssum = (const float*)(p.ws + WS_SSUM);
    bf16_t* OG2 = (bf16_t*)(p.ws + WS_OG2);
    for (int i = tid; i < 8 * 98; i += 512) { const int b = i / 98, j = i % 98;
        const int e = (j < 48) ? j * 4 : (CV_PADL + SEQ + (j - 48) * 4); *(u32x2*)(lds + b * CV_RS + e * 2) = (u32x2){0u, 0u}; }
    { const float w0 = p.conv_w[c], w1 = p.conv_w[3072 + c], w2 = p.conv_w[6144 + c], bias = p.conv_b[c];
        for (int i = tid; i < 8 * 1024; i += 512) { const int b = i >> 10, t = (i & 1023) * 4; float u[4];
            sconv4(PT + ((size_t)(b * 4096 + c)) * 4096, t, w0, w1, w2, bias, u);
            u32x2 w; w.x = pk2(u[0], u[1]); w.y = pk2(u[2], u[3]); *(u32x2*)(lds + b * CV_RS + (CV_PADL + t) * 2) = w; } }
    conv_load_filter(lds, GR + (size_t)c * 8192);
    __syncthreads();
    f32x16 acc[2][2];
    conv_mfma_loop(lds, acc, wid, lane);
    __syncthreads();
    { const float invs = 1.0f / ssum[c], sk = p.skip[c];
        const float w0 = p.conv_w[1024 + c], w1 = p.conv_w[3072 + 1024 + c], w2 = p.conv_w[6144 + 1024 + c], bias = p.conv_b[1024 + c];
        const int b = l31 & 7;
#pragma unroll
        for (int n = 0; n < 2; ++n) { const int i = 4 * (2 * wid + n) + (l31 >> 3);
#pragma unroll
            for (int mt = 0; mt < 2; ++mt)
#pragma unroll
                for (int g = 0; g < 4; ++g) { const int t = 64 * i + 32 * mt + 8 * g + 4 * hi; float x1[4];
                    sconv4(PT + ((size_t)(b * 4096 + 1024 + c)) * 4096, t, w0, w1, w2, bias, x1);
                    char* up = lds + b * CV_RS + (CV_PADL + t) * 2; const u32x2 vw = *(const u32x2*)up;
                    const float z0 = x1[0] * (acc[n][mt][4 * g] * invs + sk * lo_bf(vw.x)), z1 = x1[1] * (acc[n][mt][4 * g + 1] * invs + sk * hi_bf(vw.x));
                    const float z2 = x1[2] * (acc[n][mt][4 * g + 2] * invs + sk * lo_bf(vw.y)), z3 = x1[3] * (acc[n][mt][4 * g + 3] * invs + sk * hi_bf(vw.y));
                    u32x2 w; w.x = pk2(z0, z1); w.y = pk2(z2, z3); *(u32x2*)up = w; } } }
    conv_load_filter(lds, GR + (size_t)(1024 + c) * 8192);
    __syncthreads();
    conv_mfma_loop(lds, acc, wid, lane);
    { const float invs = 1.0f / ssum[1024 + c], sk = p.skip[1024 + c];
        const float w0 = p.conv_w[2048 + c], w1 = p.conv_w[3072 + 2048 + c], w2 = p.conv_w[6144 + 2048 + c], bias = p.conv_b[2048 + c];
        const int b = l31 & 7;
#pragma unroll
        for (int n = 0; n < 2; ++n) { const int i = 4 * (2 * wid + n) + (l31 >> 3);
#pragma unroll
            for (int mt = 0; mt < 2; ++mt)
#pragma unroll
                for (int g = 0; g < 4; ++g) { const int t = 64 * i + 32 * mt + 8 * g + 4 * hi; float x2[4];
                    sconv4(PT + ((size_t)(b * 4096 + 2048 + c)) * 4096, t, w0, w1, w2, bias, x2);
                    const u32x2 zw = *(const u32x2*)(lds + b * CV_RS + (CV_PADL + t) * 2);
                    const u32x2 gw = *(const u32x2*)(PT + ((size_t)(b * 4096 + 3072 + c)) * 4096 + t);
                    const float y0 = x2[0] * (acc[n][mt][4 * g] * invs + sk * lo_bf(zw.x)) * silu(lo_bf(gw.x)), y1 = x2[1] * (acc[n][mt][4 * g + 1] * invs + sk * hi_bf(zw.x)) * silu(hi_bf(gw.x));
                    const float y2 = x2[2] * (acc[n][mt][4 * g + 2] * invs + sk * lo_bf(zw.y)) * silu(lo_bf(gw.y)), y3 = x2[3] * (acc[n][mt][4 * g + 3] * invs + sk * hi_bf(zw.y)) * silu(hi_bf(gw.y));
                    u32x2 w; w.x = pk2(y0, y1); w.y = pk2(y2, y3); *(u32x2*)(OG2 + ((size_t)(b * 1024 + c)) * 4096 + t) = w; } } }
    __syncthreads();
}

struct Raw3 { u32x2 mid; unsigned halo; };
DEV Raw3 ld_raw3(const bf16_t* px, int t) {
    Raw3 r; r.mid = *(const u32x2*)(px + t);
    const unsigned a = px[t - 1], b = px[t + 4];
    r.halo = (t > 0 ? a : 0u) | ((t + 4 < SEQ ? b : 0u) << 16);
    return r;
}
DEV void sconv_raw(const Raw3& r, float w0, float w1, float w2, float bias, float* u) {
    const float pm = lo_bf(r.halo), pp = hi_bf(r.halo), q0 = lo_bf(r.mid.x), q1 = hi_bf(r.mid.x), q2 = lo_bf(r.mid.y), q3 = hi_bf(r.mid.y);
    u[0] = w0 * pm + w1 * q0 + w2 * q1 + bias; u[1] = w0 * q0 + w1 * q1 + w2 * q2 + bias; u[2] = w0 * q1 + w1 * q2 + w2 * q3 + bias; u[3] = w0 * q2 + w1 * q3 + w2 * pp + bias;
}
struct FiltRegs { u32x4 a[2], b[2]; };
DEV void filt_load(FiltRegs& f, const bf16_t* gr, int tid) {
#pragma unroll
    for (int rnd = 0; rnd < 2; ++rnd) { const int ch = tid + rnd * 512; f.a[rnd] = *(const u32x4*)(gr + ch * 8);
        const int ch1 = ch + 1 < 1024 ? ch + 1 : ch; const u32x4 t = *(const u32x4*)(gr + ch1 * 8); f.b[rnd] = (ch + 1 < 1024) ? t : (u32x4){0u, 0u, 0u, 0u}; }
}
DEV void filt_store(char* lds, const FiltRegs& f, int tid) {
#pragma unroll
    for (int rnd = 0; rnd < 2; ++rnd) { const int ch = tid + rnd * 512; const u32x4 a = f.a[rnd], bq = f.b[rnd];
        const unsigned w[8] = {a.x, a.y, a.z, a.w, bq.x, bq.y, bq.z, bq.w};
        char* fp = lds + CV_UB + ch * 16;
        *(u32x4*)(fp) = a;
        u32x4 c1, c2, c3;
        c1.x = __builtin_amdgcn_alignbit(w[1], w[0], 16); c1.y = __builtin_amdgcn_alignbit(w[2], w[1], 16); c1.z = __builtin_amdgcn_alignbit(w[3], w[2], 16); c1.w = __builtin_amdgcn_alignbit(w[4], w[3], 16);
        c2 = (u32x4){w[1], w[2], w[3], w[4]};
        c3.x = __builtin_amdgcn_alignbit(w[2], w[1], 16); c3.y = __builtin_amdgcn_alignbit(w[3], w[2], 16); c3.z = __builtin_amdgcn_alignbit(w[4], w[3], 16); c3.w = __builtin_amdgcn_alignbit(w[5], w[4], 16);
        *(u32x4*)(fp + CV_FS) = c1; *(u32x4*)(fp + 2 * CV_FS) = c2; *(u32x4*)(fp + 3 * CV_FS) = c3; }
}
#define CV_T(k) (64 * (4 * (2 * wid + ((k) >> 3)) + (l31 >> 3)) + 32 * (((k) >> 2) & 1) + 8 * ((k) & 3) + 4 * hi)
#define CV_LANE_IDS() int tid = threadIdx.x; asm volatile("" : "+v"(tid));   \
    const int lane = tid & 63, wid = __builtin_amdgcn_readfirstlane(tid >> 6), l31 = lane & 31, hi = lane >> 5, eb = l31 & 7; (void)eb; (void)hi; (void)wid
DEV void conv_stage_load(char* lds, const Params& p, int c) {
    CV_LANE_IDS();
    const bf16_t* PT = (const bf16_t*)(p.ws + WS_PT); const bf16_t* GR = (const bf16_t*)(p.ws + WS_GR);
    FiltRegs f0; filt_load(f0, GR + (size_t)c * 8192, tid);
    Raw3 ru[16];
#pragma unroll
    for (int k = 0; k < 16; ++k) { const int i = tid + k * 512, b = i >> 10, t = (i & 1023) * 4; ru[k] = ld_raw3(PT + ((size_t)(b * 4096 + c)) * 4096, t); }
    for (int i = tid; i < 8 * 98; i += 512) { const int b = i / 98, j = i % 98;
        const int e = (j < 48) ? j * 4 : (CV_PADL + SEQ + (j - 48) * 4); *(u32x2*)(lds + b * CV_RS + e * 2) = (u32x2){0u, 0u}; }
    const float w0 = p.conv_w[c], w1 = p.conv_w[3072 + c], w2 = p.conv_w[6144 + c], bias = p.conv_b[c];
#pragma unroll
    for (int k = 0; k < 16; ++k) { const int i = tid + k * 512, b = i >> 10, t = (i & 1023) * 4; float u[4]; sconv_raw(ru[k], w0, w1, w2, bias, u);
        u32x2 w; w.x = pk2(u[0], u[1]); w.y = pk2(u[2], u[3]); *(u32x2*)(lds + b * CV_RS + (CV_PADL + t) * 2) = w; }
    filt_store(lds, f0, tid);
}
DEV void conv_stage_epi0(char* lds, const Params& p, int c, const f32x16 (&acc)[2][2]) {
    CV_LANE_IDS();
    const bf16_t* PT = (const bf16_t*)(p.ws + WS_PT); const bf16_t* GR = (const bf16_t*)(p.ws + WS_GR); const float* ssum = (const float*)(p.ws + WS_SSUM);
    FiltRegs f1; filt_load(f1, GR + (size_t)(1024 + c) * 8192, tid);
    const bf16_t* px1 = PT + ((size_t)(eb * 4096 + 1024 + c)) * 4096;
    Raw3 r1[16];
#pragma unroll
    for (int k = 0; k < 16; ++k) r1[k] = ld_raw3(px1, CV_T(k));
    const float a0 = p.conv_w[1024 + c], a1 = p.conv_w[3072 + 1024 + c], a2 = p.conv_w[6144 + 1024 + c], ab = p.conv_b[1024 + c];
    const float invs = 1.0f / ssum[c], sk = p.skip[c];
#pragma unroll
    for (int k = 0; k < 16; ++k) { const int n = k >> 3, mt = (k >> 2) & 1, g = k & 3; const int t = CV_T(k);
        float x1[4]; sconv_raw(r1[k], a0, a1, a2, ab, x1);
        char* up = lds + eb * CV_RS + (CV_PADL + t) * 2; const u32x2 vw = *(const u32x2*)up;
        const float z0 = x1[0] * (acc[n][mt][4 * g] * invs + sk * lo_bf(vw.x)), z1 = x1[1] * (acc[n][mt][4 * g + 1] * invs + sk * hi_bf(vw.x));
        const float z2 = x1[2] * (acc[n][mt][4 * g + 2] * invs + sk * lo_bf(vw.y)), z3 = x1[3] * (acc[n][mt][4 * g + 3] * invs + sk * hi_bf(vw.y));
        u32x2 w; w.x = pk2(z0, z1); w.y = pk2(z2, z3); *(u32x2*)up = w; }
    filt_store(lds, f1, tid);
}
DEV void conv_stage_epi1(char* lds, const Params& p, int c, const f32x16 (&acc)[2][2]) {
    CV_LANE_IDS();
    const bf16_t* PT = (const bf16_t*)(p.ws + WS_PT); const float* ssum = (const float*)(p.ws + WS_SSUM); bf16_t* OG2 = (bf16_t*)(p.ws + WS_OG2);
    const bf16_t* px2 = PT + ((size_t)(eb * 4096 + 2048 + c)) * 4096; const bf16_t* pg = PT + ((size_t)(eb * 4096 + 3072 + c)) * 4096;
    Raw3 r2[16]; u32x2 rg[16];
#pragma unroll
    for (int k = 0; k < 16; ++k) { r2[k] = ld_raw3(px2, CV_T(k)); rg[k] = *(const u32x2*)(pg + CV_T(k)); }
    const float b0 = p.conv_w[2048 + c], b1 = p.conv_w[3072 + 2048 + c], b2 = p.conv_w[6144 + 2048 + c], bb = p.conv_b[2048 + c];
    const float invs = 1.0f / ssum[1024 + c], sk = p.skip[1024 + c];
#pragma unroll
    for (int k = 0; k < 16; ++k) { const int n = k >> 3, mt = (k >> 2) & 1, g = k & 3; const int t = CV_T(k);
        float x2[4]; sconv_raw(r2[k], b0, b1, b2, bb, x2);
        const u32x2 zw = *(const u32x2*)(lds + eb * CV_RS + (CV_PADL + t) * 2);
        const float y0 = x2[0] * silu(lo_bf(rg[k].x)) * (acc[n][mt][4 * g] * invs + sk * lo_bf(zw.x)), y1 = x2[1] * silu(hi_bf(rg[k].x)) * (acc[n][mt][4 * g + 1] * invs + sk * hi_bf(zw.x));
        const float y2 = x2[2] * silu(lo_bf(rg[k].y)) * (acc[n][mt][4 * g + 2] * invs + sk * lo_bf(zw.y)), y3 = x2[3] * silu(hi_bf(rg[k].y)) * (acc[n][mt][4 * g + 3] * invs + sk * hi_bf(zw.y));
        u32x2 w; w.x = pk2(y0, y1); w.y = pk2(y2, y3); *(u32x2*)(OG2 + ((size_t)(eb * 1024 + c)) * 4096 + t) = w; }
}
DEV void conv_stage_mfma(const char* lds, f32x16 (&acc)[2][2]) { CV_LANE_IDS(); conv_mfma_loop(lds, acc, wid, lane); }
DEV void conv_unit2(char* lds, const Params& p, int c) {
    conv_stage_load(lds, p, c);
    __syncthreads();
    f32x16 acc[2][2];
    conv_stage_mfma(lds, acc);
    __syncthreads();
    conv_stage_epi0(lds, p, c, acc);
    __syncthreads();
    conv_stage_mfma(lds, acc);
    conv_stage_epi1(lds, p, c, acc);
    __syncthreads();
}
#undef CV_T
#undef CV_LANE_IDS

#define XB_TMO      128
#define XB_XCNT(j)  (256  + 64 * (j))
#define XB_XSUB(j)  (1280 + 64 * (j))
#define XB_XGEN(j)  (2304 + 64 * (j))
#define XB_TOP      3328
#define XB_TOPGEN   3392
#define XCD_BAR_WORDS 3456
#define XB_SPIN_CAP (1u << 20)
DEV unsigned xb_ld(unsigned* p) { return __hip_atomic_load(p, __ATOMIC_RELAXED, __HIP_MEMORY_SCOPE_AGENT); }
DEV unsigned xb_add(unsigned* p, unsigned v) { return __hip_atomic_fetch_add(p, v, __ATOMIC_RELAXED, __HIP_MEMORY_SCOPE_AGENT); }
DEV unsigned xb_xcc_id() { return (unsigned)__builtin_amdgcn_s_getreg((3 << 11) | 20) & 0xFu; }
#define XB_SPIN(cond, bar) do { unsigned _sp = 0; while (cond) { __builtin_amdgcn_s_sleep(1); \
    if ((++_sp & 255u) == 0u) { if (xb_ld(&(bar)[XB_TMO])) break; if (_sp > XB_SPIN_CAP) { atomicAdd(&(bar)[XB_TMO], 1u); break; } } } } while (0)
struct XcdBarrier { unsigned* bar; unsigned x; volatile LAS unsigned* st; };
DEV XcdBarrier xcd_barrier_post(unsigned* bar, volatile LAS unsigned* st) {
    XcdBarrier b; b.bar = bar; b.x = xb_xcc_id(); b.st = st;
    if (threadIdx.x == 0) (void)xb_add(&bar[XB_XCNT(b.x)], 1u);
    return b;
}
DEV void xcd_barrier_complete(unsigned* bar, unsigned x, unsigned& nloc, unsigned& nx) {
    const unsigned G = gridDim.x * gridDim.y * gridDim.z;
    unsigned sum, cnt, mine, sp = 0u;
    for (;;) {
        sum = 0u; cnt = 0u; mine = 0u;
#pragma unroll
        for (unsigned j = 0; j < 16; ++j) { const unsigned c = xb_ld(&bar[XB_XCNT(j)]); sum += c; cnt += (c > 0u) ? 1u : 0u; mine = (j == x) ? c : mine; }
        if (sum == G) break;
        __builtin_amdgcn_s_sleep(1);
        if ((++sp & 255u) == 0u) { if (xb_ld(&bar[XB_TMO])) break; if (sp > XB_SPIN_CAP) { atomicAdd(&bar[XB_TMO], 1u); break; } }
    }
    nloc = mine > 0u ? mine : 1u; nx = cnt > 0u ? cnt : 1u;
}
DEV void xcd_barrier(const XcdBarrier& b) {
    asm volatile("s_waitcnt vmcnt(0)" ::: "memory");
    __syncthreads();
    if (threadIdx.x == 0) {
        unsigned* bar = b.bar;
        __builtin_amdgcn_s_waitcnt(0);
        unsigned nloc = b.st[0], nx = b.st[1];
        if (nloc == 0u) { xcd_barrier_complete(bar, b.x, nloc, nx); b.st[0] = nloc; b.st[1] = nx; }
        const unsigned old = xb_add(&bar[XB_XSUB(b.x)], 1u);
        const unsigned gen = old / nloc;
        if (old + 1u == (gen + 1u) * nloc) {
            __builtin_amdgcn_fence(__ATOMIC_RELEASE, "agent");
            asm volatile("s_waitcnt vmcnt(0)" ::: "memory");
            const unsigned og = xb_add(&bar[XB_TOP], 1u);
            const unsigned tg = og / nx;
            if (og + 1u == (tg + 1u) * nx) xb_add(&bar[XB_TOPGEN], 1u);
            else XB_SPIN(xb_ld(&bar[XB_TOPGEN]) == tg, bar);
            __builtin_amdgcn_fence(__ATOMIC_ACQUIRE, "agent");
            xb_add(&bar[XB_XGEN(b.x)], 1u);
            asm volatile("s_waitcnt vmcnt(0)" ::: "memory");
        } else {
            XB_SPIN(xb_ld(&bar[XB_XGEN(b.x)]) == gen, bar);
            __builtin_amdgcn_fence(__ATOMIC_ACQUIRE, "agent");
            asm volatile("s_waitcnt vmcnt(0)" ::: "memory");
        }
    }
    __syncthreads();
}

constexpr int NPHASE = 12;
__global__ void __launch_bounds__(512) fwd_kernel(Params p) {
    extern __shared__ __attribute__((aligned(16))) char lds[];
    char* ws = p.ws;
    volatile LAS unsigned* bst = (volatile LAS unsigned*)(LAS char*)(lds + LDS_BYTES - 64);
    if (threadIdx.x < 16) bst[threadIdx.x] = 0u;
    __syncthreads();
    XcdBarrier xbar; xbar.bar = (unsigned*)(ws + WS_CTL); xbar.x = 0; xbar.st = bst;
    if (MK_LAUNCHES == 1) xbar = xcd_barrier_post((unsigned*)(ws + WS_CTL), bst);
#define SEAM(k) do { if (MK_LAUNCHES == 1 && (k) + 1 < p.ph_hi) { if ((k) == 0) cg::this_grid().sync(); else xcd_barrier(xbar); } } while (0)
#ifndef PHASE_MASK
#define PHASE_MASK 0xFFF
#endif
#define IN(k) (((PHASE_MASK >> (k)) & 1) && p.ph_lo <= (k) && (k) < p.ph_hi)
#define REP(k) for (int rep_ = 0; rep_ < ((PROBE_REPEAT == (k)) ? 2 : 1); ++rep_)
    if (IN(0)) { REP(0) phase_prep(lds, p); SEAM(0); }
    if (IN(1)) {
        for (int rep_ = 0; rep_ < ((PROBE_REPEAT == 21) ? 2 : 1); ++rep_) {
        const bool dummy = (PROBE_REPEAT == 21 && rep_ == 0);
        EpiFilt ef{(bf16_t*)(ws + (dummy ? WS_PRAW : WS_GR)), p.f_b3};
        gemm_phase<false, EpiFilt>(lds, (const bf16_t*)(ws + WS_W3), 64, (const bf16_t*)(ws + WS_HID2), 64, 4096, 4096, 64, ef); }
        REP(1) phase_norm0(p); SEAM(1); }
    if (IN(2)) {
        REP(2) { pg8::Gemm g{(const bf16_t*)(ws + WS_H0), (const bf16_t*)(ws + WS_WIN), NALL, AINP, DM}; pg8::StaticOrder S; S.init(NALL, AINP, (int)gridDim.x, (int)blockIdx.x);
            pg8::EpiBf16 E{(bf16_t*)(ws + WS_PRAW), (size_t)AINP, 0, 0};
            pg8::gemm_phase<pg8::EpiBf16, pg8::StaticOrder, true, true>((PG8_LAS unsigned char*)lds, g, S, E); }
        SEAM(2); }
    if (IN(3)) { filt_sums(p); REP(3) phase_post(p); SEAM(3); }
    if (IN(4)) {
        const float* rp = (const float*)(ws + WS_ROPE);
        REP(4) {
        EpiUq eq{(bf16_t*)(ws + WS_QM), rp + 2048, rp + 2560};
        gemm_phase<false, EpiUq>(lds, (const bf16_t*)(ws + WS_CQN), 256, (const bf16_t*)(ws + WS_WUQ), 256, NTOK, 768, 256, eq);
        EpiUkv ek{(bf16_t*)(ws + WS2_KM), (bf16_t*)(ws + WS2_VM)};
        gemm_phase<false, EpiUkv>(lds, (const bf16_t*)(ws + WS_CKVN), 128, (const bf16_t*)(ws + WS_WUKV), 128, NALL, 1024, 128, ek); }
        SEAM(4); }
    if (IN(5)) { REP(5) phase_attn(lds, p); SEAM(5); }
    if (IN(6)) {
        REP(6) { pg8::Gemm g{(const bf16_t*)(ws + WS2_OG), (const bf16_t*)(ws + WS_WOUT), NTOK, DM, DM}; pg8::StaticOrder S; S.init(NTOK, DM, (int)gridDim.x, (int)blockIdx.x);
            pg8::EpiResF32 E{p.x, p.out, (const float*)(ws + WS_MOD0), (DBG_SKIP & 1) ? 0.f : 1.f};
            pg8::gemm_phase<pg8::EpiResF32, pg8::StaticOrder, true, true>((PG8_LAS unsigned char*)lds, g, S, E); }
        SEAM(6); }
    if (IN(7)) { REP(7) phase_norm1(p); SEAM(7); }
    if (IN(8)) {
        REP(8) { pg8::Gemm g{(const bf16_t*)(ws + WS_HWIN), (const bf16_t*)(ws + WS_H1), 4096, NTOK, DM}; pg8::StaticOrder S; S.init(4096, NTOK, (int)gridDim.x, (int)blockIdx.x);
            pg8::EpiBf16 E{(bf16_t*)(ws + WS_PT), (size_t)4096, 4096, (size_t)4096 * 4096};
            pg8::gemm_phase<pg8::EpiBf16, pg8::StaticOrder, true, true>((PG8_LAS unsigned char*)lds, g, S, E); }
        SEAM(8); }
    if (IN(9)) { REP(9) for (int c = blockIdx.x; c < 1024; c += gridDim.x) conv_unit2(lds, p, c); SEAM(9); }
    if (IN(10)) {
        REP(10) {
        EpiRes e{p.out, (PROBE_REPEAT == 10 && rep_ == 0) ? (float*)(ws + WS_PT) : p.out, (const float*)(ws + WS_MOD1), (DBG_SKIP & 2) ? 0.f : 1.f};
        const bf16_t* OG2 = (const bf16_t*)(ws + WS_OG2); const bf16_t* W = (const bf16_t*)(ws + WS_HWOUT);
        const int nt = (NTOK / 256) * (DM / 128);
        for (int t = blockIdx.x; t < nt; t += gridDim.x) { const int ti = t / 8, tj = t % 8; const int b = ti >> 4, l0 = (ti & 15) * 256;
            gemm_tile<true, EpiRes>(lds, OG2 + (size_t)b * 1024 * 4096 + l0, 4096, W + (size_t)tj * 128 * DM, DM, DM, e, ti * 256, tj * 128); }
        }
        SEAM(10); }
    if (IN(11)) { phase_final(p); }
#undef SEAM
#undef IN
}

extern "C" void kernel_launch(void* const* d_in, const int* in_sizes, int n_in, void* d_out, int out_size, void* d_ws, size_t ws_size, hipStream_t stream) {
    static int grid = 0;
    if (grid == 0) {
        if (n_in != 28 || out_size != NTOK * DM || ws_size < WS_END) { fprintf(stderr, "kernel_launch: unexpected shapes n_in %d out %d ws %zu\n", n_in, out_size, ws_size); grid = -1; return; }
        int dev = 0, cus = 0, per_cu = 0;
        hipGetDevice(&dev); hipDeviceGetAttribute(&cus, hipDeviceAttributeMultiprocessorCount, dev);
        if (hipFuncSetAttribute((const void*)fwd_kernel, hipFuncAttributeMaxDynamicSharedMemorySize, LDS_BYTES) != hipSuccess) { fprintf(stderr, "hipFuncSetAttribute failed\n"); grid = -1; return; }
        hipOccupancyMaxActiveBlocksPerMultiprocessor(&per_cu, (const void*)fwd_kernel, 512, LDS_BYTES);
        if (per_cu < 1) { fprintf(stderr, "occupancy query says %d\n", per_cu); per_cu = 1; }
        grid = cus * 1;
        (void)hipGetLastError();
    }
    if (grid < 0) return;
    Params p{};
    const float** pp = (const float**)&p;
    for (int i = 0; i < 28; ++i) pp[i] = (const float*)d_in[i];
    p.out = (float*)d_out; p.ws = (char*)d_ws;
#if MK_LAUNCHES == 1
    if (hipMemsetAsync((char*)d_ws + WS_CTL, 0, CTL_BYTES, stream) != hipSuccess) { fprintf(stderr, "memset failed\n"); return; }
    p.ph_lo = 0; p.ph_hi = NPHASE;
    void* args[] = {&p};
    hipError_t e = hipLaunchCooperativeKernel((const void*)fwd_kernel, dim3(grid), dim3(512), args, LDS_BYTES, stream);
    if (e != hipSuccess) fprintf(stderr, "cooperative launch failed: %s (grid %d)\n", hipGetErrorString(e), grid);
#else
    for (int k = 0; k < NPHASE; ++k) { p.ph_lo = k; p.ph_hi = k + 1; hipLaunchKernelGGL(fwd_kernel, dim3(grid), dim3(512), LDS_BYTES, stream, p); }
#endif
}
```

Baseline: 2.477 ms.

## Port MLA up-projections to pg8 GEMM, rework transposes, prefetch norm rows, shrink attention pipeline

Moves the MLA query and key/value up-projection GEMMs onto the pg8 GEMM path, with new fused RoPE/scale and K/V-split epilogues. Rewrites weight transposes to run per wave without block syncs. Adds next-row register prefetch in the norm phases and cuts the attention K/V prefetch depth to free registers. Also derives thread ids from a hardware wave-slot table in LDS, replaces the first grid sync with the XCD barrier, and raises one unroll factor. This bundles many unrelated ideas and relies on the hardware-slot thread-id mapping being correct.

```diff
diff --git a/kernel.hip b/kernel.hip
--- a/kernel.hip
+++ b/kernel.hip
@@ -72,6 +72,13 @@
 
 constexpr int LDS_BYTES = 150 * 1024;
 
+extern __shared__ __attribute__((aligned(16))) char lds_dyn[];
+constexpr int LDS_WTAB = LDS_BYTES - 64 - 256;
+__device__ __forceinline__ int lane_id() { int r; asm volatile("v_mbcnt_lo_u32_b32 %0, -1, 0\n\tv_mbcnt_hi_u32_b32 %0, -1, %0" : "=v"(r)); return r; }
+__device__ __forceinline__ int hw_slot() { return (int)(__builtin_amdgcn_s_getreg((5 << 11) | 4) & 63u); }
+__device__ __forceinline__ int wave_idx() { return __builtin_amdgcn_readfirstlane(*(volatile __attribute__((address_space(3))) int*)(__attribute__((address_space(3))) char*)(lds_dyn + LDS_WTAB + 4 * hw_slot())); }
+#define TID() (wave_idx() * 64 + lane_id())
+
 DEV float bf2f(bf16_t v) { return __uint_as_float(((unsigned)v) << 16); }
 DEV unsigned pk2(float lo, float hi) { f32x2 v = {lo, hi}; bf16x2_t b = __builtin_convertvector(v, bf16x2_t); return __builtin_bit_cast(unsigned, b); }
 DEV bf16_t f2bf(float f) { return (bf16_t)(pk2(f, 0.f) & 0xffffu); }
@@ -99,7 +106,7 @@
 
 template <bool TR, class Epi>
 DEV void gemm_tile(char* lds, const bf16_t* __restrict__ R, size_t ldr, const bf16_t* __restrict__ C, size_t ldc, int K, const Epi& epi, int ti0, int tj0) {
-    const int tid = threadIdx.x, lane = tid & 63, wid = tid >> 6;
+    const int tid = TID(), lane = tid & 63, wid = tid >> 6;
     const int wi = wid >> 1, wj = wid & 1, l31 = lane & 31, hi = lane >> 5;
     f32x16 acc[2][2];
 #pragma unroll
@@ -239,7 +246,7 @@
     }
 };
 DEV void filt_sums(const Params& p) {
-    const int wid = threadIdx.x >> 6, lane = threadIdx.x & 63; bf16_t* GR = (bf16_t*)(p.ws + WS_GR); float* ssum = (float*)(p.ws + WS_SSUM);
+    const int wid = TID() >> 6, lane = TID() & 63; bf16_t* GR = (bf16_t*)(p.ws + WS_GR); float* ssum = (float*)(p.ws + WS_SSUM);
     for (int row = blockIdx.x * 8 + wid; row < 2048; row += gridDim.x * 8) {
         bf16_t* g = GR + (size_t)row * 8192; float s = 0.f;
         u32x4 w[16];
@@ -302,6 +309,55 @@
                     *(u32x4*)(rowp + bj * HALF) = w; } }
     }
 };
+
+struct EpiUkvPg {
+    static constexpr bool PERM = true, AFTER_DRAIN = false;
+    bf16_t* KM; bf16_t* VM;
+    __device__ __forceinline__ void operator()(const f32x4 (&acc)[2][2][4][2], const Unit& u, int wr, int wc, int fr, int fq) const {
+        asm volatile("" : "+v"(fr), "+v"(fq));
+        const int row0 = u.pm * BM + wr * 64 + fr; const int e0 = 32 * wc + 8 * fq;
+        const bool isk = (wc < 2);
+        bf16_t* base = isk ? KM + (size_t)row0 * 768 + 2 * u.pn * 96 + e0 : VM + (size_t)row0 * 512 + 2 * u.pn * 64 + (e0 - 64);
+        const int ld = isk ? 768 : 512, hs = isk ? 96 : 64;
+#pragma unroll
+        for (int ai = 0; ai < 2; ++ai)
+#pragma unroll
+            for (int m = 0; m < 4; ++m)
+#pragma unroll
+                for (int bj = 0; bj < 2; ++bj) { const f32x4 v0 = acc[ai][bj][m][0], v1 = acc[ai][bj][m][1];
+                    u32x4 w; w.x = cvt_pk_bf16(v0[0], v0[1]); w.y = cvt_pk_bf16(v0[2], v0[3]); w.z = cvt_pk_bf16(v1[0], v1[1]); w.w = cvt_pk_bf16(v1[2], v1[3]);
+                    *(u32x4*)(base + (ai * HALF + m * 16) * ld + bj * hs) = w; }
+    }
+};
+struct EpiUqPg {
+    static constexpr bool PERM = true, AFTER_DRAIN = false;
+    bf16_t* QM; const float* cos32; const float* sin32; float sc;
+    __device__ __forceinline__ void operator()(const f32x4 (&acc)[2][2][4][2], const Unit& u, int wr, int wc, int fr, int fq) const {
+        asm volatile("" : "+v"(fr), "+v"(fq));
+        const int row0 = u.pm * BM + wr * 64 + fr;
+        bf16_t* base = QM + (size_t)row0 * 768 + u.pn * BM + 32 * wc + 8 * fq;
+        const int g0 = 8 * u.pn + wc;
+        const bool sgn = (fq & 1) != 0;
+#pragma unroll
+        for (int bj = 0; bj < 2; ++bj) { const bool pe = (((g0 + 4 * bj) % 3) == 2);
+#pragma unroll
+            for (int ai = 0; ai < 2; ++ai)
+#pragma unroll
+                for (int m = 0; m < 4; ++m) { const int rr = ai * HALF + m * 16; u32x4 w;
+#pragma unroll
+                    for (int n = 0; n < 2; ++n) { f32x4 v = acc[ai][bj][m][n];
+                        if (pe) { f32x4 o;
+#pragma unroll
+                            for (int e = 0; e < 4; ++e) o[e] = __shfl_xor(v[e], 16);
+                            const int l = (row0 + rr) & 4095, pos = (fq < 2) ? (l >> 6) : (l & 63);
+                            const f32x4 cv = *(const f32x4*)(cos32 + pos * 8 + 4 * n), sv = *(const f32x4*)(sin32 + pos * 8 + 4 * n);
+                            v = sgn ? (v * cv + o * sv) : (v * cv - o * sv); }
+                        v = v * sc;
+                        if (n == 0) { w.x = cvt_pk_bf16(v[0], v[1]); w.y = cvt_pk_bf16(v[2], v[3]); } else { w.z = cvt_pk_bf16(v[0], v[1]); w.w = cvt_pk_bf16(v[2], v[3]); } }
+                    *(u32x4*)(base + rr * 768 + bj * HALF) = w;
+                    asm volatile("" ::: "memory"); } }
+    }
+};
 struct EpiResF32 {
     static constexpr bool PERM = false, AFTER_DRAIN = false;
     const float* base; float* out; const float* mod; float gmul;
@@ -332,7 +388,8 @@
 };
 template <class Epi, class Sched, bool ALIGN_EPI = false, bool SP2 = false>
 __device__ __forceinline__ void gemm_phase(PG8_LAS unsigned char* lds, const Gemm g, const Sched& S, const Epi& E) {
-    const int tid = threadIdx.x, wid = __builtin_amdgcn_readfirstlane(tid >> 6), lane = tid & 63, wr = wid >> 2, wc = wid & 3, fr = lane & 15, fq = lane >> 4;
+    int tid_ = TID(); asm volatile("" : "+v"(tid_));
+    const int tid = tid_, wid = __builtin_amdgcn_readfirstlane(tid >> 6), lane = tid & 63, wr = wid >> 2, wc = wid & 3, fr = lane & 15, fq = lane >> 4;
     const int K = g.K, nt = K / BK;
     unsigned voffA[2], voffB[2];
 #pragma unroll
@@ -450,24 +507,26 @@
 }
 }
 
-DEV void transpose_item(char* lds, const float* W, int K, int N, int Npad, bf16_t* WT, int item) {
-    float* tile = (float*)lds;
-    const int nb = Npad / 64, kb = item / nb, nbi = item % nb, k0 = kb * 64, n0 = nbi * 64;
-    const int tid = threadIdx.x;
-    { const int kk = tid >> 4, n4 = (tid & 15) * 4;
-#pragma unroll
-        for (int p = 0; p < 2; ++p) { f32x4 v = {0.f, 0.f, 0.f, 0.f}; if (n0 + n4 < N) v = *(const f32x4*)(W + (size_t)(k0 + kk + 32 * p) * N + n0 + n4);
-            float* d = tile + (kk + 32 * p) * 65 + n4; d[0] = v.x; d[1] = v.y; d[2] = v.z; d[3] = v.w; } }
-    __syncthreads();
-    { const int n = tid >> 3, kc = tid & 7; float v[8];
-#pragma unroll
-        for (int j = 0; j < 8; ++j) v[j] = tile[(kc * 8 + j) * 65 + n];
-        *(u32x4*)(WT + (size_t)(n0 + n) * K + k0 + kc * 8) = pack8(v); }
-    __syncthreads();
+DEV void transpose_item(float* scr, const float* W, int K, int N, int Npad, bf16_t* WT, int item, int lane) {
+    const int nblk = Npad / 32, kb = item / nblk, nb = item % nblk, k0 = 64 * kb, n0 = 32 * nb;
+    const bool valid = (n0 < N);
+    float v[32];
+#pragma unroll
+    for (int i = 0; i < 32; ++i) { const int kk = 2 * i + (lane >> 5); v[i] = valid ? W[(size_t)(k0 + kk) * N + n0 + (lane & 31)] : 0.f; }
+#pragma unroll
+    for (int i = 0; i < 32; ++i) { const int kk = 2 * i + (lane >> 5); scr[kk * 33 + (lane & 31)] = v[i]; }
+    asm volatile("s_waitcnt lgkmcnt(0)" ::: "memory");
+    const int c = lane & 7;
+#pragma unroll
+    for (int j = 0; j < 4; ++j) { const int n = (lane >> 3) + 8 * j; const float* sp = scr + (8 * c) * 33 + n; float o[8];
+#pragma unroll
+        for (int e = 0; e < 8; ++e) o[e] = sp[e * 33];
+        *(u32x4*)(WT + (size_t)(n0 + n) * K + k0 + 8 * c) = pack8(o); }
+    asm volatile("s_waitcnt lgkmcnt(0)" ::: "memory");
 }
 
 DEV void mod_item(char* lds, const Params& p, int item) {
-    const int layer = item / 96, n0 = (item % 96) * 32, tid = threadIdx.x;
+    const int layer = item / 96, n0 = (item % 96) * 32, tid = TID();
     float* s = (float*)lds;
     float* red = s + 9 * 1024;
     for (int i = tid; i < 9 * 1024; i += 512) { const int v = i >> 10, k = i & 1023; const float cv = (v < 8) ? p.c[v * 1024 + k] : p.c_ctx[k]; s[i] = silu(cv); }
@@ -476,7 +535,7 @@
     float acc[9];
 #pragma unroll
     for (int v = 0; v < 9; ++v) acc[v] = 0.f;
-#pragma unroll 8
+#pragma unroll 16
     for (int kk = 0; kk < 64; ++kk) { const int k = kc * 64 + kk; const float w = W[(size_t)k * 3072];
 #pragma unroll
         for (int v = 0; v < 9; ++v) acc[v] += s[v * 1024 + k] * w; }
@@ -515,7 +574,7 @@
 }
 
 DEV void phase_prep(char* lds, const Params& p) {
-    const int tid = threadIdx.x, wid = tid >> 6, lane = tid & 63;
+    const int tid = TID(), wid = tid >> 6, lane = tid & 63;
     { const int gt = blockIdx.x * 512 + tid;
         if (gt < 2048) ((float*)(p.ws + WS_SSUM))[gt] = 0.f;
         float* rp = (float*)(p.ws + WS_ROPE);
@@ -524,24 +583,29 @@
     for (int it = blockIdx.x; it < 192; it += gridDim.x) mod_item(lds, p, it);
     for (int t = blockIdx.x * 8 + wid; t < 4096; t += gridDim.x * 8) hid2_row(lds, p, t, wid, lane);
     __syncthreads();
-    constexpr int I_WIN = 16 * 36, I_UQ = 4 * 12, I_UKV = 2 * 16, I_WO = 256, I_HIN = 16 * 64, I_HO = 256, I_W3 = 64;
+    constexpr int I_WIN = 16 * (AINP / 32), I_UQ = 4 * 24, I_UKV = 2 * 32, I_WO = 16 * 32, I_HIN = 16 * 128, I_HO = 16 * 32, I_W3 = 128;
     constexpr int NIT = I_WIN + I_UQ + I_UKV + I_WO + I_HIN + I_HO + I_W3;
-    for (int it = blockIdx.x; it < NIT; it += gridDim.x) {
+    float* scr = (float*)lds + wid * (64 * 33);
+    for (int it = blockIdx.x * 8 + wid; it < NIT; it += gridDim.x * 8) {
         int r = it;
-        if (r < I_WIN) { transpose_item(lds, p.w_in, 1024, AIN, AINP, (bf16_t*)(p.ws + WS_WIN), r); continue; } r -= I_WIN;
-        if (r < I_UQ) { transpose_item(lds, p.w_uq, 256, 768, 768, (bf16_t*)(p.ws + WS_WUQ), r); continue; } r -= I_UQ;
-        if (r < I_UKV) { transpose_item(lds, p.w_ukv, 128, 1024, 1024, (bf16_t*)(p.ws + WS_WUKV), r); continue; } r -= I_UKV;
-        if (r < I_WO) { transpose_item(lds, p.w_out, 1024, 1024, 1024, (bf16_t*)(p.ws + WS_WOUT), r); continue; } r -= I_WO;
-        if (r < I_HIN) { transpose_item(lds, p.hy_w_in, 1024, 4096, 4096, (bf16_t*)(p.ws + WS_HWIN), r); continue; } r -= I_HIN;
-        if (r < I_HO) { transpose_item(lds, p.hy_w_out, 1024, 1024, 1024, (bf16_t*)(p.ws + WS_HWOUT), r); continue; } r -= I_HO;
-        transpose_item(lds, p.f_w3, 64, 4096, 4096, (bf16_t*)(p.ws + WS_W3), r);
-    }
-}
-
-DEV void modnorm_row(const float* xr, const float* nw, const float* shift, const float* scale, bf16_t* orow, int lane) {
-    f32x4 v[4]; float s = 0.f;
-#pragma unroll
-    for (int j = 0; j < 4; ++j) { v[j] = *(const f32x4*)(xr + lane * 4 + 256 * j); s += v[j].x * v[j].x + v[j].y * v[j].y + v[j].z * v[j].z + v[j].w * v[j].w; }
+        if (r < I_HIN) { transpose_item(scr, p.hy_w_in, 1024, 4096, 4096, (bf16_t*)(p.ws + WS_HWIN), r, lane); continue; } r -= I_HIN;
+        if (r < I_WIN) { transpose_item(scr, p.w_in, 1024, AIN, AINP, (bf16_t*)(p.ws + WS_WIN), r, lane); continue; } r -= I_WIN;
+        if (r < I_WO) { transpose_item(scr, p.w_out, 1024, 1024, 1024, (bf16_t*)(p.ws + WS_WOUT), r, lane); continue; } r -= I_WO;
+        if (r < I_HO) { transpose_item(scr, p.hy_w_out, 1024, 1024, 1024, (bf16_t*)(p.ws + WS_HWOUT), r, lane); continue; } r -= I_HO;
+        if (r < I_UQ) { transpose_item(scr, p.w_uq, 256, 768, 768, (bf16_t*)(p.ws + WS_WUQ), r, lane); continue; } r -= I_UQ;
+        if (r < I_UKV) { transpose_item(scr, p.w_ukv, 128, 1024, 1024, (bf16_t*)(p.ws + WS_WUKV), r, lane); continue; } r -= I_UKV;
+        transpose_item(scr, p.f_w3, 64, 4096, 4096, (bf16_t*)(p.ws + WS_W3), r, lane);
+    }
+}
+
+DEV void row_load(f32x4 (&v)[4], const float* xr, int lane) {
+#pragma unroll
+    for (int j = 0; j < 4; ++j) v[j] = *(const f32x4*)(xr + lane * 4 + 256 * j);
+}
+DEV void modnorm_row(const f32x4 (&v)[4], const float* nw, const float* shift, const float* scale, bf16_t* orow, int lane) {
+    float s = 0.f;
+#pragma unroll
+    for (int j = 0; j < 4; ++j) s += v[j].x * v[j].x + v[j].y * v[j].y + v[j].z * v[j].z + v[j].w * v[j].w;
     const float r = rsqrtf(wave_sum(s) * (1.0f / DM) + EPS);
 #pragma unroll
     for (int j = 0; j < 4; ++j) { const int c0 = lane * 4 + 256 * j;
@@ -549,30 +613,49 @@
         const float o0 = v[j].x * r * w.x * (1.f + sc.x) + sh.x, o1 = v[j].y * r * w.y * (1.f + sc.y) + sh.y, o2 = v[j].z * r * w.z * (1.f + sc.z) + sh.z, o3 = v[j].w * r * w.w * (1.f + sc.w) + sh.w;
         u32x2 pk; pk.x = pk2(o0, o1); pk.y = pk2(o2, o3); *(u32x2*)(orow + c0) = pk; }
 }
-
+DEV const float* norm0_src(const Params& p, int row) { return row < NTOK ? p.x + (size_t)row * DM : p.ctx + (size_t)(row - NTOK) * DM; }
 DEV void phase_norm0(const Params& p) {
-    const int wid = threadIdx.x >> 6, lane = threadIdx.x & 63; const float* mod0 = (const float*)(p.ws + WS_MOD0); bf16_t* H0 = (bf16_t*)(p.ws + WS_H0);
-    for (int row = blockIdx.x * 8 + wid; row < NALL; row += gridDim.x * 8) {
-        const float* xr; int v;
-        if (row < NTOK) { xr = p.x + (size_t)row * DM; v = row >> 12; } else { xr = p.ctx + (size_t)(row - NTOK) * DM; v = 8; }
-        modnorm_row(xr, p.norm_w, mod0 + v * 3072, mod0 + v * 3072 + 1024, H0 + (size_t)row * DM, lane);
+    const int wid = TID() >> 6, lane = TID() & 63; const float* mod0 = (const float*)(p.ws + WS_MOD0); bf16_t* H0 = (bf16_t*)(p.ws + WS_H0);
+    const int stride = gridDim.x * 8; int row = blockIdx.x * 8 + wid;
+    f32x4 cur[4], nxt[4];
+    if (row < NALL) row_load(cur, norm0_src(p, row), lane);
+    for (; row < NALL; row += stride) {
+        { const int rn = row + stride < NALL ? row + stride : row; row_load(nxt, norm0_src(p, rn), lane); }
+        const int v = row < NTOK ? (row >> 12) : 8;
+        modnorm_row(cur, p.norm_w, mod0 + v * 3072, mod0 + v * 3072 + 1024, H0 + (size_t)row * DM, lane);
+#pragma unroll
+        for (int j = 0; j < 4; ++j) cur[j] = nxt[j];
     }
 }
 DEV void phase_norm1(const Params& p) {
-    const int wid = threadIdx.x >> 6, lane = threadIdx.x & 63; const float* mod1 = (const float*)(p.ws + WS_MOD1); bf16_t* H1 = (bf16_t*)(p.ws + WS_H1);
-    for (int row = blockIdx.x * 8 + wid; row < NTOK; row += gridDim.x * 8) { const int v = row >> 12;
-        modnorm_row(p.out + (size_t)row * DM, p.norm_w + DM, mod1 + v * 3072, mod1 + v * 3072 + 1024, H1 + (size_t)row * DM, lane); }
+    const int wid = TID() >> 6, lane = TID() & 63; const float* mod1 = (const float*)(p.ws + WS_MOD1); bf16_t* H1 = (bf16_t*)(p.ws + WS_H1);
+    const int stride = gridDim.x * 8; int row = blockIdx.x * 8 + wid;
+    f32x4 cur[4], nxt[4];
+    if (row < NTOK) row_load(cur, p.out + (size_t)row * DM, lane);
+    for (; row < NTOK; row += stride) {
+        { const int rn = row + stride < NTOK ? row + stride : row; row_load(nxt, p.out + (size_t)rn * DM, lane); }
+        const int v = row >> 12;
+        modnorm_row(cur, p.norm_w + DM, mod1 + v * 3072, mod1 + v * 3072 + 1024, H1 + (size_t)row * DM, lane);
+#pragma unroll
+        for (int j = 0; j < 4; ++j) cur[j] = nxt[j];
+    }
 }
 DEV void phase_final(const Params& p) {
-    const int wid = threadIdx.x >> 6, lane = threadIdx.x & 63;
-    for (int row = blockIdx.x * 8 + wid; row < NTOK; row += gridDim.x * 8) {
-        float* xr = p.out + (size_t)row * DM; f32x4 v[4]; float s = 0.f;
-#pragma unroll
-        for (int j = 0; j < 4; ++j) { v[j] = *(const f32x4*)(xr + lane * 4 + 256 * j); s += v[j].x * v[j].x + v[j].y * v[j].y + v[j].z * v[j].z + v[j].w * v[j].w; }
+    const int wid = TID() >> 6, lane = TID() & 63;
+    const int stride = gridDim.x * 8; int row = blockIdx.x * 8 + wid;
+    f32x4 v[4], nxt[4];
+    if (row < NTOK) row_load(v, p.out + (size_t)row * DM, lane);
+    for (; row < NTOK; row += stride) {
+        { const int rn = row + stride < NTOK ? row + stride : row; row_load(nxt, p.out + (size_t)rn * DM, lane); }
+        float* xr = p.out + (size_t)row * DM; float s = 0.f;
+#pragma unroll
+        for (int j = 0; j < 4; ++j) s += v[j].x * v[j].x + v[j].y * v[j].y + v[j].z * v[j].z + v[j].w * v[j].w;
         const float r = rsqrtf(wave_sum(s) * (1.0f / DM) + EPS);
 #pragma unroll
         for (int j = 0; j < 4; ++j) { const int c0 = lane * 4 + 256 * j; const f32x4 w = *(const f32x4*)(p.final_w + c0);
             f32x4 o; o.x = v[j].x * r * w.x; o.y = v[j].y * r * w.y; o.z = v[j].z * r * w.z; o.w = v[j].w * r * w.w; *(f32x4*)(xr + c0) = o; }
+#pragma unroll
+        for (int j = 0; j < 4; ++j) v[j] = nxt[j];
     }
 }
 
@@ -589,7 +672,7 @@
     I.c32[0] = *(const f32x4*)t32; I.c32[1] = *(const f32x4*)(t32 + 4); I.s32[0] = *(const f32x4*)(t32 + 512); I.s32[1] = *(const f32x4*)(t32 + 516);
 }
 DEV void phase_post(const Params& p) {
-    const int wid = threadIdx.x >> 6, lane = threadIdx.x & 63;
+    const int wid = TID() >> 6, lane = TID() & 63;
     const bf16_t* PRAW = (const bf16_t*)(p.ws + WS_PRAW);
     bf16_t* QA = (bf16_t*)(p.ws + WS_QA); bf16_t* KA = (bf16_t*)(p.ws + WS_KA); bf16_t* VA = (bf16_t*)(p.ws + WS_VA);
     bf16_t* CQN = (bf16_t*)(p.ws + WS_CQN); bf16_t* CKVN = (bf16_t*)(p.ws + WS_CKVN); bf16_t* G = (bf16_t*)(p.ws + WS_G); bf16_t* KM = (bf16_t*)(p.ws + WS2_KM);
@@ -692,7 +775,7 @@
 DEV void attn_unit(char* lds, const bf16_t* __restrict__ Q, int ldq, int qcol, const bf16_t* __restrict__ Kp, int ldk, int kcol, const bf16_t* __restrict__ Vp, int ldv, int vcol,
                    const bf16_t* __restrict__ Gt, bf16_t* OG, int ocol, int b, int q0) {
     constexpr int KRS = (DQK + 8) * 2, KB = 64 * KRS, VRS = 192, VB = 64 * VRS, STG = KB + VB, NKS = DQK / 16, KCH = DQK / 8;
-    const int tid = threadIdx.x, lane = tid & 63, wid = tid >> 6, l31 = lane & 31, hi = lane >> 5;
+    const int tid = TID(), lane = tid & 63, wid = tid >> 6, l31 = lane & 31, hi = lane >> 5;
     bf16x8 qf[NKS];
     { const bf16_t* qp = Q + (size_t)(b * SEQ + q0 + wid * 32 + l31) * ldq + qcol + hi * 8;
 #pragma unroll
@@ -781,6 +864,9 @@
             *(u32x2*)(OG + off) = w; }
 }
 
+DEV float max3f_s(float a, float b, float c) { float r; asm("v_max3_f32 %0, %1, %2, %3" : "=v"(r) : "v"(a), "v"(b), "v"(c)); return r; }
+DEV float max2f_s(float a, float b) { float r; asm("v_max_f32_e32 %0, %1, %2" : "=v"(r) : "v"(a), "v"(b)); return r; }
+DEV float fadd_s(float a, float b) { float r; asm("v_add_f32_e32 %0, %1, %2" : "=v"(r) : "v"(a), "v"(b)); return r; }
 DEV float swapmax32(float v) { auto rr = __builtin_amdgcn_permlane32_swap(__float_as_uint(v), __float_as_uint(v), false, false); return fmaxf(__uint_as_float(rr[0]), __uint_as_float(rr[1])); }
 DEV float swapsum32(float v) { auto rr = __builtin_amdgcn_permlane32_swap(__float_as_uint(v), __float_as_uint(v), false, false); return __uint_as_float(rr[0]) + __uint_as_float(rr[1]); }
 template <int DQK>
@@ -789,7 +875,7 @@
     constexpr int KRS = (DQK + 8) * 2, KB = 64 * KRS, VRS = 192, VB = 64 * VRS, NKS = DQK / 16, KCH = DQK / 8, VOFF = 2 * KB;
     constexpr float THR = 8.0f;
     constexpr int NT = LK / 64;
-    const int tid = threadIdx.x, lane = tid & 63, wid = tid >> 6, l31 = lane & 31, hi = lane >> 5;
+    const int tid = TID(), lane = tid & 63, wid = tid >> 6, l31 = lane & 31, hi = lane >> 5;
     bf16x8 qf[NKS];
     { const bf16_t* qp = Q + (size_t)(b * SEQ + q0 + wid * 32 + l31) * ldq + qcol + hi * 8;
 #pragma unroll
@@ -799,7 +885,7 @@
     const bool k2 = K2 && (tid + 512 < KCH * 64);
     const int kr0 = tid / KCH, kc0 = tid % KCH, kr1 = k2 ? (tid + 512) / KCH : kr0, kc1 = k2 ? (tid + 512) % KCH : kc0;
     const int vr = tid >> 3, vc = tid & 7;
-    u32x4 skX0, skX1 = {0u, 0u, 0u, 0u}, svX, skY0, skY1 = {0u, 0u, 0u, 0u}, svY;
+    u32x4 skX0, skX1 = {0u, 0u, 0u, 0u}, svX;
 #define A_LOADK(t, S) do { const int tt_ = (t) < NT ? (t) : NT - 1; const size_t kp_ = (size_t)tt_ * 64; sk##S##0 = *(const u32x4*)(kbase + (kp_ + kr0) * ldk + kc0 * 8); if (K2) sk##S##1 = *(const u32x4*)(kbase + (kp_ + kr1) * ldk + kc1 * 8); } while (0)
 #define A_LOADV(t, S) do { const int tt_ = (t) < NT ? (t) : NT - 1; sv##S = *(const u32x4*)(vbase + ((size_t)tt_ * 64 + vr) * ldv + vc * 8); } while (0)
 #define A_STOREK(slot, S) do { char* b_ = lds + (slot) * KB; *(u32x4*)(b_ + kr0 * KRS + kc0 * 16) = sk##S##0; if (K2) *(u32x4*)(b_ + kr1 * KRS + kc1 * 16) = sk##S##1; } while (0)
@@ -817,15 +903,14 @@
             const bf16x8 ka = *(const bf16x8*)(kb_ + ks * 32); const bf16x8 kb2 = *(const bf16x8*)(kb_ + 32 * KRS + ks * 32); \
             if (ks == 0) { P0 = __builtin_amdgcn_mfma_f32_32x32x16_bf16(ka, qf[0], negm, 0, 0, 0); P1 = __builtin_amdgcn_mfma_f32_32x32x16_bf16(kb2, qf[0], negm, 0, 0, 0); } \
             else { P0 = __builtin_amdgcn_mfma_f32_32x32x16_bf16(ka, qf[ks], P0, 0, 0, 0); P1 = __builtin_amdgcn_mfma_f32_32x32x16_bf16(kb2, qf[ks], P1, 0, 0, 0); } } } while (0)
-    A_LOADK(0, X); A_LOADV(0, X); A_LOADK(1, Y); A_LOADV(1, Y); A_STOREK(0, X); A_STOREV(0, X); A_STOREK(1, Y);
-    A_LOADK(2, Y);
+    A_LOADK(0, X); A_LOADV(0, X); A_STOREK(0, X); A_STOREV(0, X); A_LOADK(1, X); A_STOREK(1, X);
     __syncthreads();
     f32x16 pA0, pA1, pB0, pB1;
 #pragma unroll
     for (int r = 0; r < 16; ++r) { pB0[r] = 0.f; pB1[r] = 0.f; }
     A_QK(pA0, pA1, 0);
 #define A_STEP(P0, P1, N0, N1, t, SL, SS) do { \
-        A_LOADK((t) + 3, SL); A_LOADV((t) + 2, SL); \
+        A_LOADK((t) + 2, SL); A_LOADV((t) + 1, SL); \
         A_QK(N0, N1, ((t) + 1) & 1); \
         float a_ = fmaxf(fmaxf(P0[0], P0[1]), P1[0]), c_ = fmaxf(fmaxf(P0[2], P0[3]), P1[1]); a_ = fmaxf(fmaxf(a_, P1[2]), P1[3]); \
         _Pragma("unroll") for (int r = 4; r < 16; r += 4) { a_ = fmaxf(fmaxf(a_, P0[r]), P0[r + 1]); c_ = fmaxf(fmaxf(c_, P0[r + 2]), P0[r + 3]); a_ = fmaxf(fmaxf(a_, P1[r]), P1[r + 1]); c_ = fmaxf(fmaxf(c_, P1[r + 2]), P1[r + 3]); } \
@@ -853,8 +938,8 @@
         A_STOREK((t) & 1, SS); A_STOREV(((t) + 1) & 1, SS); \
         __syncthreads(); } while (0)
     for (int t = 0; t < NT; t += 2) {
-        A_STEP(pA0, pA1, pB0, pB1, t, X, Y);
-        A_STEP(pB0, pB1, pA0, pA1, t + 1, Y, X);
+        A_STEP(pA0, pA1, pB0, pB1, t, X, X);
+        A_STEP(pB0, pB1, pA0, pA1, t + 1, X, X);
     }
 #undef A_STEP
 #undef A_QK
@@ -889,7 +974,7 @@
 constexpr int CV_UB = 8 * CV_RS;
 constexpr int CV_FS = 16416;
 DEV void conv_load_filter(char* lds, const bf16_t* gr) {
-    const int tid = threadIdx.x;
+    const int tid = TID();
 #pragma unroll
     for (int rnd = 0; rnd < 2; ++rnd) {
         const int ch = tid + rnd * 512;
@@ -977,7 +1062,7 @@
     for (int j = 0; j < 4; ++j) conv_step<false, true>(lds, acc, a_off, b_off, dlo + 67 + j);
 }
 DEV void conv_unit(char* lds, const Params& p, int c) {
-    const int tid = threadIdx.x, lane = tid & 63, wid = tid >> 6, l31 = lane & 31, hi = lane >> 5;
+    const int tid = TID(), lane = tid & 63, wid = tid >> 6, l31 = lane & 31, hi = lane >> 5;
     const bf16_t* PT = (const bf16_t*)(p.ws + WS_PT); const bf16_t* GR = (const bf16_t*)(p.ws + WS_GR); const float* ssum = (const float*)(p.ws + WS_SSUM);
     bf16_t* OG2 = (bf16_t*)(p.ws + WS_OG2);
     for (int i = tid; i < 8 * 98; i += 512) { const int b = i / 98, j = i % 98;
@@ -1056,7 +1141,7 @@
         *(u32x4*)(fp + CV_FS) = c1; *(u32x4*)(fp + 2 * CV_FS) = c2; *(u32x4*)(fp + 3 * CV_FS) = c3; }
 }
 #define CV_T(k) (64 * (4 * (2 * wid + ((k) >> 3)) + (l31 >> 3)) + 32 * (((k) >> 2) & 1) + 8 * ((k) & 3) + 4 * hi)
-#define CV_LANE_IDS() int tid = threadIdx.x; asm volatile("" : "+v"(tid));   \
+#define CV_LANE_IDS() int tid = TID(); asm volatile("" : "+v"(tid));   \
     const int lane = tid & 63, wid = __builtin_amdgcn_readfirstlane(tid >> 6), l31 = lane & 31, hi = lane >> 5, eb = l31 & 7; (void)eb; (void)hi; (void)wid
 DEV void conv_stage_load(char* lds, const Params& p, int c) {
     CV_LANE_IDS();
@@ -1141,7 +1226,7 @@
 struct XcdBarrier { unsigned* bar; unsigned x; volatile LAS unsigned* st; };
 DEV XcdBarrier xcd_barrier_post(unsigned* bar, volatile LAS unsigned* st) {
     XcdBarrier b; b.bar = bar; b.x = xb_xcc_id(); b.st = st;
-    if (threadIdx.x == 0) (void)xb_add(&bar[XB_XCNT(b.x)], 1u);
+    if (TID() == 0) (void)xb_add(&bar[XB_XCNT(b.x)], 1u);
     return b;
 }
 DEV void xcd_barrier_complete(unsigned* bar, unsigned x, unsigned& nloc, unsigned& nx) {
@@ -1160,7 +1245,7 @@
 DEV void xcd_barrier(const XcdBarrier& b) {
     asm volatile("s_waitcnt vmcnt(0)" ::: "memory");
     __syncthreads();
-    if (threadIdx.x == 0) {
+    if (TID() == 0) {
         unsigned* bar = b.bar;
         __builtin_amdgcn_s_waitcnt(0);
         unsigned nloc = b.st[0], nx = b.st[1];
@@ -1188,14 +1273,16 @@
 
 constexpr int NPHASE = 12;
 __global__ void __launch_bounds__(512) fwd_kernel(Params p) {
-    extern __shared__ __attribute__((aligned(16))) char lds[];
+    char* lds = lds_dyn;
     char* ws = p.ws;
     volatile LAS unsigned* bst = (volatile LAS unsigned*)(LAS char*)(lds + LDS_BYTES - 64);
-    if (threadIdx.x < 16) bst[threadIdx.x] = 0u;
-    __syncthreads();
-    XcdBarrier xbar; xbar.bar = (unsigned*)(ws + WS_CTL); xbar.x = 0; xbar.st = bst;
-    if (MK_LAUNCHES == 1) xbar = xcd_barrier_post((unsigned*)(ws + WS_CTL), bst);
-#define SEAM(k) do { if (MK_LAUNCHES == 1 && (k) + 1 < p.ph_hi) { if ((k) == 0) cg::this_grid().sync(); else xcd_barrier(xbar); } } while (0)
+    { const int t0 = threadIdx.x;
+        if (t0 < 16) bst[t0] = 0u;
+        if ((t0 & 63) == 0) *(volatile LAS int*)(LAS char*)(lds + LDS_WTAB + 4 * hw_slot()) = t0 >> 6; }
+    __syncthreads();
+    if (MK_LAUNCHES == 1) (void)xcd_barrier_post((unsigned*)(ws + WS_CTL), bst);
+    if (MK_LAUNCHES == 1 && p.ph_hi > NPHASE) cg::this_grid().sync();
+#define SEAM(k) do { if (MK_LAUNCHES == 1 && (k) + 1 < p.ph_hi) { XcdBarrier xb_; xb_.bar = (unsigned*)(p.ws + WS_CTL); xb_.x = xb_xcc_id(); xb_.st = (volatile LAS unsigned*)(LAS char*)(lds + LDS_BYTES - 64); xcd_barrier(xb_); } } while (0)
 #ifndef PHASE_MASK
 #define PHASE_MASK 0xFFF
 #endif
@@ -1217,10 +1304,13 @@
     if (IN(4)) {
         const float* rp = (const float*)(ws + WS_ROPE);
         REP(4) {
-        EpiUq eq{(bf16_t*)(ws + WS_QM), rp + 2048, rp + 2560};
-        gemm_phase<false, EpiUq>(lds, (const bf16_t*)(ws + WS_CQN), 256, (const bf16_t*)(ws + WS_WUQ), 256, NTOK, 768, 256, eq);
-        EpiUkv ek{(bf16_t*)(ws + WS2_KM), (bf16_t*)(ws + WS2_VM)};
-        gemm_phase<false, EpiUkv>(lds, (const bf16_t*)(ws + WS_CKVN), 128, (const bf16_t*)(ws + WS_WUKV), 128, NALL, 1024, 128, ek); }
+        { pg8::Gemm g{(const bf16_t*)(ws + WS_CQN), (const bf16_t*)(ws + WS_WUQ), NTOK, 768, 256}; pg8::StaticOrder S; S.init(NTOK, 768, (int)gridDim.x, (int)blockIdx.x);
+            pg8::EpiUqPg E{(bf16_t*)(ws + WS_QM), rp + 2048, rp + 2560, QSC_M};
+            pg8::gemm_phase<pg8::EpiUqPg, pg8::StaticOrder, true, true>((PG8_LAS unsigned char*)lds, g, S, E); }
+        int opq_ = 0; asm volatile("" : "+s"(opq_));
+        if (opq_ == 0) { pg8::Gemm g{(const bf16_t*)(ws + WS_CKVN), (const bf16_t*)(ws + WS_WUKV), NALL, 1024, 128}; pg8::StaticOrder S; S.init(NALL, 1024, (int)gridDim.x, (int)blockIdx.x);
+            pg8::EpiUkvPg E{(bf16_t*)(ws + WS2_KM), (bf16_t*)(ws + WS2_VM)};
+            pg8::gemm_phase<pg8::EpiUkvPg, pg8::StaticOrder, true, true>((PG8_LAS unsigned char*)lds, g, S, E); } }
         SEAM(4); }
     if (IN(5)) { REP(5) phase_attn(lds, p); SEAM(5); }
     if (IN(6)) {
```

Result: faster. 2.424 ms (-2.1%).
